# Optimization experiments

Hardware: AMD Instinct MI355X
Metric: run time of the kernel (lower is better)

Reference implementation:

```python
"""Hybrid bidirectional encoder layer (DEPTH layers) with parallel head groups.

Per layer (sandwich RMSNorm around every sub-layer):
  h += 1/2 * post(SwiGLU_1(pre(h)))                       macaron half-step FFN
  h += post(W_o [norm(NA heads) | norm(dilated heads)])   parallel token mixers over one combined q/k/v projection
  h += 1/2 * post(SwiGLU_2(pre(h)))                       macaron half-step FFN
  h += post(sigmoid(pre(h) W_g) * (p[i] W_p))             per-layer input embedding
Token mixer A: 2-D neighbourhood attention on a (ROWS x GRID_W) grid, window min(8,ROWS) x 16 clamped
  at the borders, learned 2-D relative position bias.
Token mixer B: LongNet mixture of dilated sliding windows (128,1),(512,4),(2048,16), bidirectional,
  rotary positions, branches merged by their softmax denominators.
Inputs: x (BATCH, SEQ, D_MODEL) f32, p (DEPTH, BATCH, SEQ, 256) f32, per-layer weights stacked on DEPTH.
Output: (BATCH, SEQ, D_MODEL).
"""
import jax, jax.numpy as jnp
from jax import lax
import numpy as np

D_MODEL = 2048
BATCH = 2
SEQ = 8192
DEPTH = 1

GRID_W = 64
HEAD_DIM = 128
N_HEADS = D_MODEL // HEAD_DIM
N_HEADS_NA = N_HEADS // 4
N_HEADS_DIL = N_HEADS - N_HEADS_NA
W_NA = N_HEADS_NA * HEAD_DIM
W_DIL = N_HEADS_DIL * HEAD_DIM
NA_ROWS = 8
NA_COLS = 16
NA_QCOLS = 16
NA_KCOLS = NA_QCOLS + NA_COLS
DIL_PAIRS = ((128, 1), (512, 4), (2048, 16))
D_FF = 5632
PLE_DIM = 256
ROPE_THETA = 10000.0
EPS = 1e-6
NEG = -1e30


def _rmsnorm(x, g):
    xf = x.astype(jnp.float32)
    y = xf * lax.rsqrt(jnp.mean(xf * xf, axis=-1, keepdims=True) + EPS) * g.astype(jnp.float32)
    return y.astype(x.dtype)


def _swiglu(u, w_gate, w_up, w_down):
    return (jax.nn.silu(u @ w_gate) * (u @ w_up)) @ w_down


def _rope(t):
    S, hd = t.shape[2], t.shape[3]
    inv = jnp.float32(ROPE_THETA) ** (-jnp.arange(0, hd, 2, dtype=jnp.float32) / hd)
    ang = jnp.arange(S, dtype=jnp.float32)[:, None] * inv[None, :]
    cos, sin = jnp.cos(ang), jnp.sin(ang)
    tf = t.astype(jnp.float32)
    t1, t2 = tf[..., : hd // 2], tf[..., hd // 2:]
    return jnp.concatenate([t1 * cos - t2 * sin, t2 * cos + t1 * sin], axis=-1).astype(t.dtype)


def _na_indices(rows):
    kr = min(NA_ROWS, rows)
    n_cb = GRID_W // NA_QCOLS
    r = np.arange(rows)
    rs = np.clip(r - kr // 2, 0, rows - kr)
    krow = rs[:, None] + np.arange(kr)[None, :]
    cb0 = np.arange(n_cb) * NA_QCOLS
    kcs = np.clip(cb0 - NA_COLS // 2, 0, GRID_W - NA_KCOLS)
    kcol = kcs[:, None] + np.arange(NA_KCOLS)[None, :]
    qcol = cb0[:, None] + np.arange(NA_QCOLS)[None, :]
    qs = np.clip(qcol - NA_COLS // 2, 0, GRID_W - NA_COLS)
    tok = krow[:, None, :, None] * GRID_W + kcol[None, :, None, :]
    col_ok = (kcol[:, None, :] >= qs[:, :, None]) & (kcol[:, None, :] < qs[:, :, None] + NA_COLS)
    col_ok = np.broadcast_to(col_ok[:, :, None, :], (n_cb, NA_QCOLS, kr, NA_KCOLS)).reshape(n_cb, NA_QCOLS, kr * NA_KCOLS)
    dr = krow - r[:, None] + NA_ROWS - 1
    dc = np.clip(kcol[:, None, :] - qcol[:, :, None] + NA_COLS - 1, 0, 2 * NA_COLS - 2)
    return kr, n_cb, tok, col_ok, dr, dc


def _neighborhood_attention(q, k, v, rpb):
    B, H, S, hd = q.shape
    rows = S // GRID_W
    kr, n_cb, tok, col_ok, dr, dc = _na_indices(rows)
    nk = kr * NA_KCOLS
    qb = q.reshape(B, H, rows, n_cb, NA_QCOLS, hd)
    flat = tok.reshape(-1)
    kb = jnp.take(k, flat, axis=2).reshape(B, H, rows, n_cb, nk, hd)
    vb = jnp.take(v, flat, axis=2).reshape(B, H, rows, n_cb, nk, hd)
    bias = rpb[:, dr[:, None, None, :, None], dc[None, :, :, None, :]]
    bias = bias.reshape(H, rows, n_cb, NA_QCOLS, nk).astype(jnp.float32)
    s = jnp.einsum('bhrcqd,bhrckd->bhrcqk', qb, kb).astype(jnp.float32) * (hd ** -0.5) + bias[None]
    s = jnp.where(col_ok, s, NEG)
    pr = jax.nn.softmax(s, axis=-1)
    o = jnp.einsum('bhrcqk,bhrckd->bhrcqd', pr.astype(v.dtype), vb)
    return o.reshape(B, H, S, hd)


def _dilated_branch(q, k, v, window, dil):
    B, H, S, hd = q.shape
    half = window // (2 * dil)
    blk = half
    L = S // dil
    nb = -(-L // blk)
    Lp = nb * blk

    def fold(t):
        return t.reshape(B, H, L, dil, hd).transpose(0, 1, 3, 2, 4)

    def kwin(t):
        tp = jnp.pad(t, ((0, 0), (0, 0), (0, 0), (blk, Lp - L + blk), (0, 0))).reshape(B, H, dil, nb + 2, blk, hd)
        return jnp.concatenate([tp[:, :, :, :-2], tp[:, :, :, 1:-1], tp[:, :, :, 2:]], axis=4)

    qb = jnp.pad(fold(q), ((0, 0), (0, 0), (0, 0), (0, Lp - L), (0, 0))).reshape(B, H, dil, nb, blk, hd)
    kb, vb = kwin(fold(k)), kwin(fold(v))
    m_q = np.arange(nb)[:, None] * blk + np.arange(blk)[None, :]
    m_k = np.arange(nb)[:, None] * blk - blk + np.arange(3 * blk)[None, :]
    mk = m_k[:, None, :]
    valid = (np.abs(mk - m_q[:, :, None]) <= half) & (mk >= 0) & (mk < L)
    s = jnp.einsum('bhrnqd,bhrnkd->bhrnqk', qb, kb).astype(jnp.float32) * (hd ** -0.5)
    s = jnp.where(valid, s, NEG)
    mx = jnp.max(s, axis=-1, keepdims=True)
    e = jnp.exp(s - mx)
    den = jnp.sum(e, axis=-1, keepdims=True)
    o = jnp.einsum('bhrnqk,bhrnkd->bhrnqd', e, vb.astype(jnp.float32)) / den
    lse = (mx + jnp.log(den))[..., 0]
    o = o.reshape(B, H, dil, Lp, hd)[:, :, :, :L].transpose(0, 1, 3, 2, 4).reshape(B, H, S, hd)
    lse = lse.reshape(B, H, dil, Lp)[:, :, :, :L].transpose(0, 1, 3, 2).reshape(B, H, S)
    return o, lse


def _dilated_mixture(q, k, v):
    res = [_dilated_branch(q, k, v, w, d) for (w, d) in DIL_PAIRS]
    o_all = jnp.stack([r[0] for r in res], axis=0)
    wts = jax.nn.softmax(jnp.stack([r[1] for r in res], axis=0), axis=0)
    return jnp.einsum('pbhs,pbhsd->bhsd', wts, o_all).astype(q.dtype)


def _mixer(u, w_qkv, na_rpb, out_g, w_o):
    B, S, _ = u.shape
    qkv = u @ w_qkv
    cuts = np.cumsum([W_NA, W_NA, W_NA, W_DIL, W_DIL])
    qa, ka, va, qd, kd, vd = jnp.split(qkv, cuts, axis=-1)

    def heads(t):
        return t.reshape(B, S, -1, HEAD_DIM).transpose(0, 2, 1, 3)

    o_na = _neighborhood_attention(heads(qa), heads(ka), heads(va), na_rpb)
    o_dil = _dilated_mixture(_rope(heads(qd)), _rope(heads(kd)), heads(vd))
    o = jnp.concatenate([o_na, o_dil], axis=1).astype(jnp.float32)
    o = o * lax.rsqrt(jnp.mean(o * o, axis=-1, keepdims=True) + EPS)
    o = o.transpose(0, 2, 1, 3).reshape(B, S, D_MODEL) * out_g.astype(jnp.float32)
    return o.astype(u.dtype) @ w_o


def setup_inputs(seed: int = 0) -> dict:
    key = jax.random.key(seed)
    ks = jax.random.split(key, 24)
    D = D_MODEL
    f32 = jnp.float32

    def nrm(k, shape, scale):
        return jax.random.normal(k, shape, f32) * scale

    def gain(k):
        return 1.0 + 0.05 * jax.random.normal(k, (DEPTH, D), f32)

    return {
        "x": nrm(ks[0], (BATCH, SEQ, D), 1.0),
        "p": nrm(ks[1], (DEPTH, BATCH, SEQ, PLE_DIM), 1.0),
        "ffn1_pre_g": gain(ks[2]),
        "ffn1_w_gate": nrm(ks[3], (DEPTH, D, D_FF), D ** -0.5),
        "ffn1_w_up": nrm(ks[4], (DEPTH, D, D_FF), D ** -0.5),
        "ffn1_w_down": nrm(ks[5], (DEPTH, D_FF, D), D_FF ** -0.5),
        "ffn1_post_g": gain(ks[6]),
        "mix_pre_g": gain(ks[7]),
        "w_qkv": nrm(ks[8], (DEPTH, D, 3 * D), D ** -0.5),
        "na_rpb": nrm(ks[9], (DEPTH, N_HEADS_NA, 2 * NA_ROWS - 1, 2 * NA_COLS - 1), 0.1),
        "out_g": gain(ks[10]),
        "w_o": nrm(ks[11], (DEPTH, D, D), D ** -0.5),
        "mix_post_g": gain(ks[12]),
        "ffn2_pre_g": gain(ks[13]),
        "ffn2_w_gate": nrm(ks[14], (DEPTH, D, D_FF), D ** -0.5),
        "ffn2_w_up": nrm(ks[15], (DEPTH, D, D_FF), D ** -0.5),
        "ffn2_w_down": nrm(ks[16], (DEPTH, D_FF, D), D_FF ** -0.5),
        "ffn2_post_g": gain(ks[17]),
        "ple_pre_g": gain(ks[18]),
        "w_ple_gate": nrm(ks[19], (DEPTH, D, D), D ** -0.5),
        "w_ple_proj": nrm(ks[20], (DEPTH, PLE_DIM, D), PLE_DIM ** -0.5),
        "ple_post_g": gain(ks[21]),
    }


def reference(x, p, ffn1_pre_g, ffn1_w_gate, ffn1_w_up, ffn1_w_down, ffn1_post_g,
              mix_pre_g, w_qkv, na_rpb, out_g, w_o, mix_post_g,
              ffn2_pre_g, ffn2_w_gate, ffn2_w_up, ffn2_w_down, ffn2_post_g,
              ple_pre_g, w_ple_gate, w_ple_proj, ple_post_g):
    h = x
    for i in range(DEPTH):
        f = _swiglu(_rmsnorm(h, ffn1_pre_g[i]), ffn1_w_gate[i], ffn1_w_up[i], ffn1_w_down[i])
        h = h + 0.5 * _rmsnorm(f, ffn1_post_g[i])
        m = _mixer(_rmsnorm(h, mix_pre_g[i]), w_qkv[i], na_rpb[i], out_g[i], w_o[i])
        h = h + _rmsnorm(m, mix_post_g[i])
        f = _swiglu(_rmsnorm(h, ffn2_pre_g[i]), ffn2_w_gate[i], ffn2_w_up[i], ffn2_w_down[i])
        h = h + 0.5 * _rmsnorm(f, ffn2_post_g[i])
        g = jax.nn.sigmoid(_rmsnorm(h, ple_pre_g[i]) @ w_ple_gate[i])
        h = h + _rmsnorm(g * (p[i] @ w_ple_proj[i]), ple_post_g[i])
    return h
```

## Files before the change

kernel.hip:

```cpp
#include <hip/hip_runtime.h>
#include <hip/hip_cooperative_groups.h>
#include <cstdio>
namespace cg = cooperative_groups;

#define LAS __attribute__((address_space(3)))
typedef unsigned short bf16_t;
typedef short bf16x8 __attribute__((ext_vector_type(8)));
typedef short s16x4 __attribute__((ext_vector_type(4)));
typedef float f32x4 __attribute__((ext_vector_type(4)));
typedef float f32x16 __attribute__((ext_vector_type(16)));
typedef unsigned u32x4 __attribute__((ext_vector_type(4)));
typedef unsigned u32x2 __attribute__((ext_vector_type(2)));

constexpr int MTOK = 16384, SEQ = 8192, DM = 2048, DFF = 5632, NQKV = 6144, PLE = 256;
constexpr float EPS = 1e-6f;
constexpr float LOG2E = 1.4426950408889634f, LN2 = 0.6931471805599453f;
constexpr float QSCALE = 0.088388347648318440f * 1.4426950408889634f;
constexpr float NEGBIG = -1e30f;

constexpr size_t OFF_W1A = 0;
constexpr size_t OFF_W1B = OFF_W1A + (size_t)11264 * 2048 * 2;
constexpr size_t OFF_WQKV = OFF_W1B + (size_t)2048 * 5632 * 2;
constexpr size_t OFF_WPG = OFF_WQKV;
constexpr size_t OFF_WPP = OFF_WQKV + (size_t)2048 * 2048 * 2;
constexpr size_t OFF_WO = OFF_WQKV + (size_t)6144 * 2048 * 2;
constexpr size_t OFF_ROPE = OFF_WO + (size_t)2048 * 2048 * 2;
constexpr size_t OFF_PBF = OFF_ROPE + (size_t)8192 * 64 * 4 * 2;
constexpr size_t OFF_LSE = OFF_PBF + (size_t)MTOK * 256 * 2;
constexpr size_t OFF_RS = OFF_LSE + (size_t)3 * MTOK * 12 * 4;
constexpr size_t OFF_HB = OFF_RS + (size_t)MTOK * 4;
constexpr size_t OFF_F = OFF_HB + (size_t)MTOK * 2048 * 2;
constexpr size_t OFF_PP = OFF_F + (size_t)MTOK * 2048 * 2;
constexpr size_t OFF_X = OFF_PP + (size_t)MTOK * 2048 * 2;
constexpr size_t OBR_BYTES = (size_t)MTOK * 1536 * 2;
constexpr size_t OFF_BAR = OFF_X + (size_t)MTOK * 6144 * 2;
constexpr size_t WS_END = OFF_BAR + 16384;
static_assert(OFF_F + 2 * OBR_BYTES <= OFF_X && OBR_BYTES + (size_t)MTOK * 512 * 2 <= (size_t)MTOK * DM * 4, "attention scratch must fit in F+PP and d_out");
__device__ __forceinline__ bf16_t* obr_base(unsigned char* ws_, unsigned char* outb, int p) { return (bf16_t*)(p < 2 ? ws_ + OFF_F + (size_t)p * OBR_BYTES : outb); }
__device__ __forceinline__ bf16_t* ona_base(unsigned char* outb) { return (bf16_t*)(outb + OBR_BYTES); }
static_assert(WS_END <= (size_t)512 * 1024 * 1024, "workspace");

struct Params { const float* in[22]; float* out; unsigned char* ws; };

__device__ __forceinline__ unsigned cvt_pk_bf16(float lo, float hi) { unsigned r; asm volatile("v_cvt_pk_bf16_f32 %0, %1, %2" : "=v"(r) : "v"(lo), "v"(hi)); return r; }
__device__ __forceinline__ float bf_lo(unsigned w) { return __uint_as_float(w << 16); }
__device__ __forceinline__ float bf_hi(unsigned w) { return __uint_as_float(w & 0xffff0000u); }
__device__ __forceinline__ float wave_sum(float v) {
#pragma unroll
    for (int o = 1; o < 64; o <<= 1) v += __shfl_xor(v, o);
    return v;
}
__device__ __forceinline__ int fresh_tid() { int t = threadIdx.x; asm volatile("" : "+v"(t)); return t; }
__device__ __forceinline__ float fast_rcp(float x) { return __builtin_amdgcn_rcpf(x); }
__device__ __forceinline__ float fast_exp2(float x) { return __builtin_amdgcn_exp2f(x); }

namespace pg8 {
constexpr int BM = 256, BK = 64, HALF = 128, HTB = HALF * BK * 2, STAGE_BYTES = 8 * HTB, NXCD = 8, WGM = 8;
__device__ __forceinline__ int lds_byte(int r, int c) { const int st = (r >> 4) * 2 + (c >> 5), rr = r & 15, cc = c & 31, ob = rr * 64 + cc * 2; return st * 1024 + (ob ^ (((ob >> 9) & 1) << 5)); }
__device__ __forceinline__ void stage_rc(int b, int& R, int& C) { const int st = b / 1024, sb = b % 1024, swz = sb ^ (((sb >> 9) & 1) << 5); R = (st >> 1) * 16 + swz / 64; C = (st & 1) * 32 + (swz % 64) / 2; }
__device__ __forceinline__ int perm32(int rho) { const int n = rho >> 4, i = rho & 15; return 8 * (i >> 2) + 4 * n + (i & 3); }
struct Unit { int pm, pn; };
struct Gemm { const bf16_t* A; const bf16_t* Bt; int M, N, K; };
struct StaticOrder {
    int nM, nN, nwg, G, c;
    __device__ void init(int M, int N, int G_, int c_) { nM = M / BM; nN = N / BM; nwg = nM * nN; G = G_; c = c_; }
    __device__ bool next(int i, Unit& u) const {
        const long L = (long)i * G + c; if (L >= nwg) return false;
        int wgid = (int)L; { const int q = nwg / NXCD, r = nwg % NXCD, xcd = wgid % NXCD, off = wgid / NXCD; wgid = (xcd < r ? xcd * (q + 1) : r * (q + 1) + (xcd - r) * q) + off; }
        const int nig = WGM * nN, gid = wgid / nig, fm = gid * WGM, gsz = (nM - fm) < WGM ? (nM - fm) : WGM;
        u.pm = fm + ((wgid % nig) % gsz); u.pn = (wgid % nig) / gsz; return true;
    }
};

template <class Epi>
__device__ __forceinline__ void gemm_phase(LAS unsigned char* lds, const Gemm g, const StaticOrder& S, const Epi& E) {
    const int tid = fresh_tid(), wid = __builtin_amdgcn_readfirstlane(tid >> 6), lane = tid & 63, wr = wid >> 2, wc = wid & 3, fr = lane & 15, fq = lane >> 4;
    const int K = g.K, nt = K / BK;
    unsigned voffA[2], voffB[2];
#pragma unroll
    for (int i = 0; i < 2; ++i) { int R, C; stage_rc(tid * 16 + i * 8192, R, C); const int Rb = (R & ~31) + perm32(R & 31);
        voffA[i] = (unsigned)(R * K + C) * 2u; voffB[i] = (unsigned)(Rb * K + C) * 2u; }
    const size_t kstep = (size_t)(BK * 2);
    const size_t hstep = (size_t)HALF * K * 2;
    const size_t tstep = 2 * hstep;
    const unsigned ldsw = (unsigned)wid * 1024u;
    const int aoff = lds_byte(wr * 64 + fr, fq * 8), boff = lds_byte(wc * 32 + fr, fq * 8);
#define PG8_SA(b, h) (((b) * 2 + (h)) * HTB)
#define PG8_SB(b, h) ((4 + (b) * 2 + (h)) * HTB)
#define PG8_STAGE(bufoff, gbase, voff) do { _Pragma("unroll") for (int _i = 0; _i < 2; ++_i) \
        __builtin_amdgcn_global_load_lds((const unsigned*)((const char*)(gbase) + (voff)[_i]), (LAS unsigned*)(lds + (bufoff) + ldsw + _i * 8192), 16, 0, 0); } while (0)
#define PG8_LDA(dst, b, h) do { _Pragma("unroll") for (int m = 0; m < 4; ++m) _Pragma("unroll") for (int k = 0; k < 2; ++k) dst[m][k] = *(const LAS bf16x8*)(lds + PG8_SA(b, h) + aoff + m * 2048 + k * 1024); } while (0)
#define PG8_LDB(dst, b, h) do { _Pragma("unroll") for (int n = 0; n < 2; ++n) _Pragma("unroll") for (int k = 0; k < 2; ++k) dst[n][k] = *(const LAS bf16x8*)(lds + PG8_SB(b, h) + boff + n * 2048 + k * 1024); } while (0)
#define PG8_MMA(ai, bj, At, Bt) do { __builtin_amdgcn_s_setprio(1); _Pragma("unroll") for (int m = 0; m < 4; ++m) _Pragma("unroll") for (int n = 0; n < 2; ++n) _Pragma("unroll") for (int k = 0; k < 2; ++k) \
        acc[ai][bj][m][n] = __builtin_amdgcn_mfma_f32_16x16x32_bf16(Bt[n][k], At[m][k], acc[ai][bj][m][n], 0, 0, 0); __builtin_amdgcn_s_setprio(0); } while (0)
#define PG8_WAIT_V(n) asm volatile("s_waitcnt vmcnt(" #n ")" ::: "memory")
#define PG8_WAIT_L(n) asm volatile("s_waitcnt lgkmcnt(" #n ")" ::: "memory")
#define PG8_BAR __builtin_amdgcn_s_barrier()
#define PG8_SCHED __builtin_amdgcn_sched_barrier(0)
    Unit cur, nxt; int ui = 0;
    if (!S.next(0, cur)) return;
    f32x4 acc[2][2][4][2];
#pragma unroll
    for (int a = 0; a < 2; ++a)
#pragma unroll
        for (int b = 0; b < 2; ++b)
#pragma unroll
            for (int m = 0; m < 4; ++m)
#pragma unroll
                for (int n = 0; n < 2; ++n) acc[a][b][m][n] = (f32x4){0.f, 0.f, 0.f, 0.f};
    bf16x8 At[4][2], B0[2][2], B1[2][2];
    const char* cA = (const char*)g.A + (size_t)cur.pm * tstep; const char* cB = (const char*)g.Bt + (size_t)cur.pn * tstep;
    PG8_STAGE(PG8_SB(0, 0), cB, voffB); PG8_STAGE(PG8_SA(0, 0), cA, voffA); PG8_STAGE(PG8_SB(0, 1), cB + hstep, voffB); PG8_STAGE(PG8_SA(0, 1), cA + hstep, voffA);
    if (wr == 1) PG8_BAR;
    PG8_WAIT_V(4); PG8_BAR;
    PG8_STAGE(PG8_SB(1, 0), cB + kstep, voffB); PG8_STAGE(PG8_SA(1, 0), cA + kstep, voffA); PG8_STAGE(PG8_SB(1, 1), cB + hstep + kstep, voffB);
    PG8_WAIT_V(6); PG8_BAR;
    for (;;) {
        const bool has_next = S.next(ui + 1, nxt);
        const char* nA = has_next ? (const char*)g.A + (size_t)nxt.pm * tstep : cA; const char* nB = has_next ? (const char*)g.Bt + (size_t)nxt.pn * tstep : cB;
        for (int t = 0; t < nt; t += 2) {
            const bool last = (t == nt - 2);
            const char* a1 = cA + (size_t)(t + 1) * kstep;
            const char* a2 = last ? nA : cA + (size_t)(t + 2) * kstep; const char* b2 = last ? nB : cB + (size_t)(t + 2) * kstep;
            const char* a3 = a2 + kstep; const char* b3 = b2 + kstep;
            PG8_LDB(B0, 0, 0); PG8_SCHED; PG8_LDA(At, 0, 0); PG8_STAGE(PG8_SA(1, 1), a1 + hstep, voffA);
            PG8_WAIT_L(8); PG8_BAR; PG8_WAIT_L(0); PG8_MMA(0, 0, At, B0); PG8_BAR; PG8_SCHED;
            PG8_LDB(B1, 0, 1); PG8_STAGE(PG8_SB(0, 0), b2, voffB);
            PG8_BAR; PG8_WAIT_L(0); PG8_MMA(0, 1, At, B1); PG8_BAR;
            PG8_LDA(At, 0, 1); PG8_STAGE(PG8_SA(0, 0), a2, voffA);
            PG8_BAR; PG8_WAIT_L(0); PG8_MMA(1, 0, At, B0); PG8_BAR; PG8_SCHED;
            PG8_STAGE(PG8_SB(0, 1), b2 + hstep, voffB);
            PG8_WAIT_V(6); PG8_BAR; PG8_MMA(1, 1, At, B1); PG8_BAR;
            PG8_LDB(B0, 1, 0); PG8_SCHED; PG8_LDA(At, 1, 0); PG8_STAGE(PG8_SA(0, 1), a2 + hstep, voffA);
            PG8_WAIT_L(8); PG8_BAR; PG8_WAIT_L(0); PG8_MMA(0, 0, At, B0); PG8_BAR; PG8_SCHED;
            PG8_LDB(B1, 1, 1); PG8_STAGE(PG8_SB(1, 0), b3, voffB);
            PG8_BAR; PG8_WAIT_L(0); PG8_MMA(0, 1, At, B1); PG8_BAR;
            PG8_LDA(At, 1, 1); PG8_STAGE(PG8_SA(1, 0), a3, voffA);
            PG8_BAR; PG8_WAIT_L(0); PG8_MMA(1, 0, At, B0); PG8_BAR; PG8_SCHED;
            PG8_STAGE(PG8_SB(1, 1), b3 + hstep, voffB);
            PG8_WAIT_V(6); PG8_BAR; PG8_MMA(1, 1, At, B1); PG8_BAR;
        }
        E(acc, cur, wr, wc, fr, fq);
        if (!has_next) break;
#pragma unroll
        for (int a = 0; a < 2; ++a)
#pragma unroll
            for (int b = 0; b < 2; ++b)
#pragma unroll
                for (int m = 0; m < 4; ++m)
#pragma unroll
                    for (int n = 0; n < 2; ++n) acc[a][b][m][n] = (f32x4){0.f, 0.f, 0.f, 0.f};
        cur = nxt; cA = nA; cB = nB; ++ui;
    }
    PG8_WAIT_V(0);
    if (wr == 0) PG8_BAR;
    PG8_BAR;
#undef PG8_SA
#undef PG8_SB
#undef PG8_STAGE
#undef PG8_LDA
#undef PG8_LDB
#undef PG8_MMA
#undef PG8_WAIT_V
#undef PG8_WAIT_L
#undef PG8_BAR
#undef PG8_SCHED
}

__device__ __forceinline__ u32x4 pack8(f32x4 v0, f32x4 v1) { u32x4 w; w.x = cvt_pk_bf16(v0[0], v0[1]); w.y = cvt_pk_bf16(v0[2], v0[3]); w.z = cvt_pk_bf16(v1[0], v1[1]); w.w = cvt_pk_bf16(v1[2], v1[3]); return w; }

struct EpiPlain {
    bf16_t* O; int ldc;
    __device__ __forceinline__ void operator()(const f32x4 (&acc)[2][2][4][2], const Unit& u, int wr, int wc, int fr, int fq) const {
        const int row0 = u.pm * BM + wr * 64 + fr, col0 = u.pn * BM + wc * 32 + 8 * fq;
#pragma unroll
        for (int ai = 0; ai < 2; ++ai)
#pragma unroll
            for (int m = 0; m < 4; ++m) { bf16_t* rowp = O + (size_t)(row0 + ai * HALF + m * 16) * ldc + col0;
#pragma unroll
                for (int bj = 0; bj < 2; ++bj) *(u32x4*)(rowp + bj * HALF) = pack8(acc[ai][bj][m][0], acc[ai][bj][m][1]); }
    }
};
struct EpiSwiglu {
    bf16_t* O; const float* rs;
    __device__ __forceinline__ void operator()(const f32x4 (&acc)[2][2][4][2], const Unit& u, int wr, int wc, int fr, int fq) const {
        const int row0 = u.pm * BM + wr * 64 + fr, col0 = u.pn * HALF + wc * 32 + 8 * fq;
#pragma unroll
        for (int ai = 0; ai < 2; ++ai)
#pragma unroll
            for (int m = 0; m < 4; ++m) { bf16_t* rowp = O + (size_t)(row0 + ai * HALF + m * 16) * DFF + col0;
                const float r = rs[row0 + ai * HALF + m * 16], r2 = r * r;
                f32x4 h0, h1;
#pragma unroll
                for (int j = 0; j < 4; ++j) {
                    const float g0 = acc[ai][0][m][0][j], g1 = acc[ai][0][m][1][j];
                    h0[j] = g0 * r2 * fast_rcp(1.0f + fast_exp2(g0 * (-LOG2E * r))) * acc[ai][1][m][0][j];
                    h1[j] = g1 * r2 * fast_rcp(1.0f + fast_exp2(g1 * (-LOG2E * r))) * acc[ai][1][m][1][j]; }
                *(u32x4*)rowp = pack8(h0, h1); }
    }
};
struct EpiQkv {
    bf16_t* O; const float* rc; const float* rs; const float* rowsc;
    __device__ __forceinline__ void operator()(const f32x4 (&acc)[2][2][4][2], const Unit& u, int wr, int wc, int fr, int fq) const {
        const int row0 = u.pm * BM + wr * 64 + fr;
        if (u.pn >= 6 && u.pn < 18) {
            const int d0 = 32 * (wc & 1) + 8 * fq, col1 = u.pn * BM + HALF * (wc >> 1) + d0;
            const float sc = (u.pn < 12) ? QSCALE : 1.0f;
#pragma unroll
            for (int ai = 0; ai < 2; ++ai)
#pragma unroll
                for (int m = 0; m < 4; ++m) { const int row = row0 + ai * HALF + m * 16; const int pos = row & (SEQ - 1); const float scr_ = sc * rowsc[row];
                    const f32x4 c0 = *(const f32x4*)(rc + pos * 64 + d0), c1 = *(const f32x4*)(rc + pos * 64 + d0 + 4);
                    const f32x4 s0 = *(const f32x4*)(rs + pos * 64 + d0), s1 = *(const f32x4*)(rs + pos * 64 + d0 + 4);
                    const f32x4 a0 = acc[ai][0][m][0], a1 = acc[ai][0][m][1], b0 = acc[ai][1][m][0], b1 = acc[ai][1][m][1];
                    const f32x4 o10 = (a0 * c0 - b0 * s0) * scr_, o11 = (a1 * c1 - b1 * s1) * scr_;
                    const f32x4 o20 = (b0 * c0 + a0 * s0) * scr_, o21 = (b1 * c1 + a1 * s1) * scr_;
                    bf16_t* rowp = O + (size_t)row * NQKV + col1;
                    *(u32x4*)rowp = pack8(o10, o11); *(u32x4*)(rowp + 64) = pack8(o20, o21); }
        } else {
            const int col0 = u.pn * BM + wc * 32 + 8 * fq; const float sc = (u.pn < 2) ? QSCALE : 1.0f;
#pragma unroll
            for (int ai = 0; ai < 2; ++ai)
#pragma unroll
                for (int m = 0; m < 4; ++m) { bf16_t* rowp = O + (size_t)(row0 + ai * HALF + m * 16) * NQKV + col0; const float scr_ = sc * rowsc[row0 + ai * HALF + m * 16];
#pragma unroll
                    for (int bj = 0; bj < 2; ++bj) *(u32x4*)(rowp + bj * HALF) = pack8(acc[ai][bj][m][0] * scr_, acc[ai][bj][m][1] * scr_); }
        }
    }
};
struct EpiPle {
    bf16_t* O; const bf16_t* PP; const float* rs;
    __device__ __forceinline__ void operator()(const f32x4 (&acc)[2][2][4][2], const Unit& u, int wr, int wc, int fr, int fq) const {
        const int row0 = u.pm * BM + wr * 64 + fr, col0 = u.pn * BM + wc * 32 + 8 * fq;
#pragma unroll
        for (int ai = 0; ai < 2; ++ai)
#pragma unroll
            for (int m = 0; m < 4; ++m) { const size_t ro = (size_t)(row0 + ai * HALF + m * 16) * DM + col0; const float nr = -LOG2E * rs[row0 + ai * HALF + m * 16];
#pragma unroll
                for (int bj = 0; bj < 2; ++bj) {
                    const u32x4 pw = *(const u32x4*)(PP + ro + bj * HALF);
                    const float pv[8] = {bf_lo(pw.x), bf_hi(pw.x), bf_lo(pw.y), bf_hi(pw.y), bf_lo(pw.z), bf_hi(pw.z), bf_lo(pw.w), bf_hi(pw.w)};
                    f32x4 t0, t1;
#pragma unroll
                    for (int j = 0; j < 4; ++j) {
                        t0[j] = fast_rcp(1.0f + fast_exp2(acc[ai][bj][m][0][j] * nr)) * pv[j];
                        t1[j] = fast_rcp(1.0f + fast_exp2(acc[ai][bj][m][1][j] * nr)) * pv[4 + j]; }
                    *(u32x4*)(O + ro + bj * HALF) = pack8(t0, t1); } }
    }
};
}

struct CvtDesc { const float* W0; const float* W1; bf16_t* Bt; int K, Nsrc, nslots, mode; const float* gk; };
struct CvtPos { int k0, s0, c0; const float* W; };
__device__ __forceinline__ CvtPos cvt_pos(const CvtDesc& d, int item) {
    const int nblk = d.nslots >> 5, kb = item / nblk, nb = item - kb * nblk; CvtPos p; p.k0 = 64 * kb; p.s0 = 32 * nb; p.W = d.W0; p.c0 = p.s0;
    if (d.mode == 1) { const int tile = p.s0 >> 8, bj = (p.s0 >> 7) & 1, q = p.s0 & 127; p.W = bj ? d.W1 : d.W0; p.c0 = tile * 128 + q; }
    else if (d.mode == 2) { const int pn = p.s0 >> 8; if (pn >= 6 && pn < 18) { const int bj = (p.s0 >> 7) & 1, q = p.s0 & 127; p.c0 = pn * 256 + 128 * (q >> 6) + 64 * bj + (q & 63); } }
    return p;
}
__device__ __forceinline__ void cvt_load(const CvtDesc& d, const CvtPos& p, f32x4 (&v)[8], int lane) {
    const int rr8 = lane >> 3, c4 = (lane & 7) * 4;
    const float* src = p.W + (size_t)(p.k0 + rr8) * d.Nsrc + p.c0 + c4;
#pragma unroll
    for (int i = 0; i < 8; ++i) v[i] = __builtin_nontemporal_load((const f32x4*)(src + (size_t)(8 * i) * d.Nsrc));
}
__device__ __forceinline__ void cvt_store(const CvtDesc& d, const CvtPos& p, f32x4 (&v)[8], LAS float* scr, int lane) {
    const int rr8 = lane >> 3, c4 = (lane & 7) * 4, k0 = p.k0, s0 = p.s0;
    if (d.gk) {
#pragma unroll
        for (int i = 0; i < 8; ++i) v[i] *= d.gk[k0 + 8 * i + rr8]; }
#pragma unroll
    for (int i = 0; i < 8; ++i) { LAS float* wp = scr + (8 * i + rr8) * 33 + c4; wp[0] = v[i][0]; wp[1] = v[i][1]; wp[2] = v[i][2]; wp[3] = v[i][3]; }
    asm volatile("s_waitcnt lgkmcnt(0)" ::: "memory");
    const int c = lane & 7;
#pragma unroll
    for (int j = 0; j < 4; ++j) { const int n = (lane >> 3) + 8 * j; const LAS float* s = scr + (8 * c) * 33 + n;
        u32x4 o; o.x = cvt_pk_bf16(s[0 * 33], s[1 * 33]); o.y = cvt_pk_bf16(s[2 * 33], s[3 * 33]); o.z = cvt_pk_bf16(s[4 * 33], s[5 * 33]); o.w = cvt_pk_bf16(s[6 * 33], s[7 * 33]);
        *(u32x4*)(d.Bt + (size_t)(s0 + n) * d.K + k0 + 8 * c) = o; }
    asm volatile("s_waitcnt lgkmcnt(0)" ::: "memory");
}
__device__ __forceinline__ void cvt_run(const CvtDesc& d, LAS unsigned char* lds, int wg, int nwg) {
    const int tid = fresh_tid(), wid = tid >> 6, lane = tid & 63, gw = wg * 8 + wid, NGW = nwg * 8; LAS float* scr = (LAS float*)(lds + wid * 8704);
    const int nitems = (d.K >> 6) * (d.nslots >> 5);
    int it = gw; if (it >= nitems) return;
    f32x4 vN[8]; CvtPos pN = cvt_pos(d, it); cvt_load(d, pN, vN, lane);
    for (; it < nitems; it += NGW) {
        f32x4 v[8]; const CvtPos p = pN;
#pragma unroll
        for (int i = 0; i < 8; ++i) v[i] = vN[i];
        if (it + NGW < nitems) { pN = cvt_pos(d, it + NGW); cvt_load(d, pN, vN, lane); }
        cvt_store(d, p, v, scr, lane);
    }
}

template <int MODE>
__device__ __forceinline__ void rowwise_phase(const float* xin, bf16_t* hb, const bf16_t* f, const float* gpost, float alpha, float* rsout, float* fout, int wg, int nwg) {
    const int tid = fresh_tid(), lane = tid & 63, gw = wg * 8 + (tid >> 6), NGW = nwg * 8;
    constexpr bool XIN = (MODE == 0 || MODE == 1), HASF = (MODE != 0);
    f32x4 xN[8]; u32x2 hN[8], fN[8];
#define ROW_LOAD(r_) do { \
        if (XIN) { const f32x4* xp_ = (const f32x4*)(xin + (size_t)(r_) * DM) + lane; _Pragma("unroll") for (int j = 0; j < 8; ++j) xN[j] = __builtin_nontemporal_load(xp_ + 64 * j); } \
        else { const u32x2* hp_ = (const u32x2*)(hb + (size_t)(r_) * DM) + lane; _Pragma("unroll") for (int j = 0; j < 8; ++j) hN[j] = hp_[64 * j]; } \
        if (HASF) { const u32x2* fp_ = (const u32x2*)(f + (size_t)(r_) * DM) + lane; _Pragma("unroll") for (int j = 0; j < 8; ++j) fN[j] = fp_[64 * j]; } } while (0)
    if (gw < MTOK) ROW_LOAD(gw);
    for (int row = gw; row < MTOK; row += NGW) {
        f32x4 h[8]; u32x2 fw[8];
#pragma unroll
        for (int j = 0; j < 8; ++j) { if (XIN) h[j] = xN[j]; else h[j] = (f32x4){bf_lo(hN[j].x), bf_hi(hN[j].x), bf_lo(hN[j].y), bf_hi(hN[j].y)}; if (HASF) fw[j] = fN[j]; }
        const int nrow = row + NGW;
        if (nrow < MTOK) ROW_LOAD(nrow);
        if (HASF) {
            f32x4 fv[8]; float ss = 0.f;
#pragma unroll
            for (int j = 0; j < 8; ++j) { const u32x2 w = fw[j]; fv[j] = (f32x4){bf_lo(w.x), bf_hi(w.x), bf_lo(w.y), bf_hi(w.y)};
                ss += (fv[j][0] * fv[j][0] + fv[j][1] * fv[j][1]) + (fv[j][2] * fv[j][2] + fv[j][3] * fv[j][3]); }
            ss = wave_sum(ss);
            const float rs = alpha * __frsqrt_rn(ss * (1.0f / DM) + EPS);
#pragma unroll
            for (int j = 0; j < 8; ++j) { const f32x4 g = ((const f32x4*)gpost)[lane + 64 * j]; h[j] += fv[j] * g * rs; }
        }
        if (MODE == 2) {
            f32x4* op = (f32x4*)(fout + (size_t)row * DM) + lane;
#pragma unroll
            for (int j = 0; j < 8; ++j) __builtin_nontemporal_store(h[j], op + 64 * j);
        } else {
            float s2 = 0.f;
#pragma unroll
            for (int j = 0; j < 8; ++j) s2 += (h[j][0] * h[j][0] + h[j][1] * h[j][1]) + (h[j][2] * h[j][2] + h[j][3] * h[j][3]);
            s2 = wave_sum(s2);
            if (lane == 0) rsout[row] = __frsqrt_rn(s2 * (1.0f / DM) + EPS);
            u32x2* up = (u32x2*)(hb + (size_t)row * DM) + lane;
#pragma unroll
            for (int j = 0; j < 8; ++j) { u32x2 w; w.x = cvt_pk_bf16(h[j][0], h[j][1]); w.y = cvt_pk_bf16(h[j][2], h[j][3]); up[64 * j] = w; }
        }
    }
#undef ROW_LOAD
}

#define KSWZ(row, colB) ((row) * 256 + ((colB) ^ (((row) & 7) << 4)))
#define SBAR() __builtin_amdgcn_sched_barrier(0)
__device__ __forceinline__ int crow(int r, int hi) { return (r & 3) + 8 * (r >> 2) + 4 * hi; }
__device__ __forceinline__ int v_st(int k, int c) { const int kk = (k & ~0xC) | ((k & 4) << 1) | ((k & 8) >> 1); return ((kk >> 3) * 4 + (c >> 5)) * 512 + ((kk & 7) * 32 + (c & 31)) * 2; }
__device__ __forceinline__ int v_rd_base(int lane) { return ((lane & 3) << 3) | (((lane >> 2) & 3) << 6) | (((lane >> 4) & 1) << 5) | (((lane >> 5) & 1) << 8); }
constexpr int v_rd_off(int d0, int ks, int half) { return d0 * 512 + ks * 4096 + half * 2048; }
template <int OFF> __device__ __forceinline__ s16x4 tr_read(int vb) {
    s16x4 r; asm volatile("ds_read_b64_tr_b16 %0, %1 offset:%2" : "=&v"(r) : "v"(vb), "i"(OFF) : "memory"); return r;
}
template <int D0> __device__ __forceinline__ void pv_one(f32x16& od, int vb, bf16x8 pa0, bf16x8 pa1, bf16x8 pa2, bf16x8 pa3) {
    const s16x4 l0 = tr_read<v_rd_off(D0, 0, 0)>(vb), h0 = tr_read<v_rd_off(D0, 0, 1)>(vb), l1 = tr_read<v_rd_off(D0, 1, 0)>(vb), h1 = tr_read<v_rd_off(D0, 1, 1)>(vb);
    const s16x4 l2 = tr_read<v_rd_off(D0, 2, 0)>(vb), h2 = tr_read<v_rd_off(D0, 2, 1)>(vb), l3 = tr_read<v_rd_off(D0, 3, 0)>(vb), h3 = tr_read<v_rd_off(D0, 3, 1)>(vb);
    asm volatile("s_waitcnt lgkmcnt(0)" ::: "memory"); SBAR();
#define PK(L, H) (bf16x8){L[0], L[1], L[2], L[3], H[0], H[1], H[2], H[3]}
    od = __builtin_amdgcn_mfma_f32_32x32x16_bf16(pa0, PK(l0, h0), od, 0, 0, 0);
    od = __builtin_amdgcn_mfma_f32_32x32x16_bf16(pa1, PK(l1, h1), od, 0, 0, 0);
    od = __builtin_amdgcn_mfma_f32_32x32x16_bf16(pa2, PK(l2, h2), od, 0, 0, 0);
    od = __builtin_amdgcn_mfma_f32_32x32x16_bf16(pa3, PK(l3, h3), od, 0, 0, 0);
#undef PK
}
__device__ __forceinline__ void qkt(f32x16& p0, f32x16& p1, const LAS unsigned char* Ks, const LAS unsigned char* qL, int r32, int hi) {
    p0 = f32x16{}; p1 = f32x16{};
#pragma unroll
    for (int d0 = 0; d0 < 8; ++d0) { const int cb = (d0 * 16 + hi * 8) * 2;
        const bf16x8 b0 = *(const LAS bf16x8*)(Ks + KSWZ(r32, cb));
        const bf16x8 b1 = *(const LAS bf16x8*)(Ks + KSWZ(32 + r32, cb));
        const bf16x8 q = *(const LAS bf16x8*)(qL + d0 * 1024);
        p0 = __builtin_amdgcn_mfma_f32_32x32x16_bf16(b0, q, p0, 0, 0, 0);
        p1 = __builtin_amdgcn_mfma_f32_32x32x16_bf16(b1, q, p1, 0, 0, 0); }
}
__device__ __forceinline__ void softmax_tile(f32x16& p0, f32x16& p1, float& m_reg, float& l_reg, float& alpha, bf16x8& pa0, bf16x8& pa1, bf16x8& pa2, bf16x8& pa3) {
    float pmax = p0[0];
#pragma unroll
    for (int r = 1; r < 16; ++r) pmax = fmaxf(pmax, p0[r]);
#pragma unroll
    for (int r = 0; r < 16; ++r) pmax = fmaxf(pmax, p1[r]);
    { auto rr = __builtin_amdgcn_permlane32_swap(__float_as_uint(pmax), __float_as_uint(pmax), false, false);
      pmax = fmaxf(__uint_as_float(rr[0]), __uint_as_float(rr[1])); }
    const float mn = (pmax > m_reg + 8.0f) ? pmax : m_reg;
    alpha = fast_exp2(m_reg - mn); m_reg = mn;
#pragma unroll
    for (int r = 0; r < 16; ++r) { p0[r] = fast_exp2(p0[r] - mn); p1[r] = fast_exp2(p1[r] - mn); }
    float ps = 0.f;
#pragma unroll
    for (int r = 0; r < 16; ++r) ps += p0[r];
#pragma unroll
    for (int r = 0; r < 16; ++r) ps += p1[r];
    { auto rr = __builtin_amdgcn_permlane32_swap(__float_as_uint(ps), __float_as_uint(ps), false, false);
      ps = __uint_as_float(rr[0]) + __uint_as_float(rr[1]); }
    l_reg = l_reg * alpha + ps;
#define PK4(P, BASE, OUT) do { unsigned a0 = cvt_pk_bf16(P[BASE + 0], P[BASE + 1]), a1 = cvt_pk_bf16(P[BASE + 2], P[BASE + 3]);   \
    unsigned b0 = cvt_pk_bf16(P[BASE + 4], P[BASE + 5]), b1 = cvt_pk_bf16(P[BASE + 6], P[BASE + 7]);                              \
    auto r0 = __builtin_amdgcn_permlane32_swap(a0, b0, false, false); auto r1 = __builtin_amdgcn_permlane32_swap(a1, b1, false, false); \
    u32x4 w = {r0[0], r1[0], r0[1], r1[1]}; OUT = *reinterpret_cast<bf16x8*>(&w); } while (0)
    PK4(p0, 0, pa0); PK4(p0, 8, pa1); PK4(p1, 0, pa2); PK4(p1, 8, pa3);
#undef PK4
}

constexpr int ATT_NA_ITEMS = 256, ATT_ITEMS = 256 + 2304;
struct AttItem { int isNA, b, h, dil, rr, n0, nbk, qoff, koff, voff, br, nb4, canmerge; };
__device__ __forceinline__ void att_decode(int item, AttItem& it) {
    it.nb4 = 1; it.canmerge = 0;
    if (item < ATT_NA_ITEMS) { it.isNA = 1; it.b = item >> 7; it.h = (item >> 5) & 3; it.dil = 1; it.rr = 0; it.n0 = 4 * (item & 31); it.nbk = 128; it.br = 0;
        it.qoff = it.h * 128; it.koff = 512 + it.h * 128; it.voff = 1024 + it.h * 128; }
    else { const int id = item - ATT_NA_ITEMS; it.isNA = 0; it.br = id / 768; int rem = id - it.br * 768; it.b = rem / 384; rem -= it.b * 384; it.h = rem >> 5; const int rg = rem & 31;
        const int lg = 2 * it.br, lgpr = 5 - lg, gm = (1 << lgpr) - 1;
        it.dil = 1 << lg; it.rr = rg >> lgpr; it.n0 = 4 * (rg & gm); it.nbk = 128 >> lg; it.canmerge = ((rg & gm) != gm) ? 1 : 0;
        it.qoff = 1536 + it.h * 128; it.koff = 3072 + it.h * 128; it.voff = 4608 + it.h * 128; }
}
__device__ __forceinline__ int att_tlo(const AttItem& it) { return it.isNA ? min(max(it.n0 - 4, 0), 120) : max(it.n0 - 1, 0); }
__device__ __forceinline__ void attn_phase(unsigned char* ws_, unsigned char* outb, const float* rpb, LAS unsigned char* lds, int wg, int nwg) {
    const int tid = fresh_tid(), wid = __builtin_amdgcn_readfirstlane(tid >> 6), lane = tid & 63, r32 = lane & 31, hi = lane >> 5;
    const bf16_t* qkv = (const bf16_t*)(ws_ + OFF_X);
    LAS unsigned char* V_lds = lds; LAS unsigned char* K_lds = lds + 32768;
    LAS float* wsf = (LAS float*)(lds + 65536) + wid * 64; LAS float* li_l = wsf; LAS float* al_l = wsf + 32;
    LAS unsigned char* oL = lds + 69888 + wid * 8192;
    LAS unsigned char* qL = oL + lane * 16;
    LAS float* rpbL = (LAS float*)(lds + 65536 + 2048);
    const int sr = tid >> 4, sc = (tid & 15) * 8, vst0 = v_st(sr, sc), vst1 = v_st(32 + sr, sc);
    const int kst0 = KSWZ(sr, sc * 2), kst1 = KSWZ(32 + sr, sc * 2);
    const int vrd = v_rd_base(lane);
    const int qb = wid >> 1, half = wid & 1, iq = 32 * half + r32;
    int vw = wg;
    int gj = -1;
    if (vw >= ATT_NA_ITEMS) return;
    AttItem cur;
#define NEXT_ITEM(ok) do { ok = true; if (gj > 8) { vw += nwg; gj = -1; } \
        if (vw >= ATT_NA_ITEMS) ok = false; \
        else if (gj < 0) { att_decode(vw, cur); gj = 0; } \
        else { att_decode(ATT_NA_ITEMS + 9 * vw + gj, cur); if (cur.canmerge && gj + 1 <= 8) cur.nb4 = 2; gj += cur.nb4; } } while (0)
    bf16x8 qreg[8], ak0, ak1, av0, av1, bk0, bk1, bv0, bv1;
#define LOADQ(it, nq_) do { const bf16_t* qp_ = qkv + ((size_t)(it).b * SEQ + (size_t)((64 * (nq_) + iq) * (it).dil + (it).rr)) * NQKV + (it).qoff + hi * 8; \
        _Pragma("unroll") for (int d0 = 0; d0 < 8; ++d0) qreg[d0] = *(const bf16x8*)(qp_ + d0 * 16); } while (0)
#define SLOAD(S, it, tt) do { const bf16_t* b_ = qkv + (size_t)(it).b * SEQ * NQKV; \
        const size_t t0_ = (size_t)((64 * (tt) + sr) * (it).dil + (it).rr) * NQKV, t1_ = (size_t)((64 * (tt) + 32 + sr) * (it).dil + (it).rr) * NQKV; \
        S##k0 = *(const bf16x8*)(b_ + t0_ + (it).koff + sc); S##k1 = *(const bf16x8*)(b_ + t1_ + (it).koff + sc); \
        S##v0 = *(const bf16x8*)(b_ + t0_ + (it).voff + sc); S##v1 = *(const bf16x8*)(b_ + t1_ + (it).voff + sc); } while (0)
#define SWRITE(S, bf) do { *(LAS bf16x8*)(V_lds + (bf) * 16384 + vst0) = S##v0; *(LAS bf16x8*)(V_lds + (bf) * 16384 + vst1) = S##v1; \
        *(LAS bf16x8*)(K_lds + (bf) * 16384 + kst0) = S##k0; *(LAS bf16x8*)(K_lds + (bf) * 16384 + kst1) = S##k1; } while (0)
#define FINALIZE(nq_) do { \
        bf16_t* ob_; int ostr_; \
        if (isNA) { ob_ = ona_base(outb) + (size_t)b_it * SEQ * 512 + h_it * 128; ostr_ = 512; } \
        else { ob_ = obr_base(ws_, outb, br_it) + (size_t)b_it * SEQ * 1536 + h_it * 128; ostr_ = 1536; } \
        if (!isNA && hi == 0) ((float*)(ws_ + OFF_LSE))[((size_t)br_it * MTOK + (size_t)b_it * SEQ + (size_t)((64 * (nq_) + iq) * dil + rr)) * 12 + h_it] = (m_reg + __log2f(l_reg)) * LN2; \
        if (hi == 0) li_l[r32] = l_reg; \
        asm volatile("s_waitcnt lgkmcnt(0)" ::: "memory"); \
        _Pragma("unroll") for (int r = 0; r < 16; ++r) { const int cr = crow(r, hi); const float rl = fast_rcp(li_l[cr]); \
            LAS bf16_t* op = (LAS bf16_t*)(oL + cr * 256) + r32; \
            _Pragma("unroll") for (int d0 = 0; d0 < 4; ++d0) op[d0 * 32] = (bf16_t)(cvt_pk_bf16(o[d0][r] * rl, 0.f) & 0xffffu); } \
        asm volatile("s_waitcnt lgkmcnt(0)" ::: "memory"); \
        { bf16_t* orow = ob_ + (size_t)((64 * (nq_) + 32 * half + (lane >> 4)) * dil + rr) * ostr_ + (lane & 15) * 8; \
          const size_t ostep = (size_t)4 * dil * ostr_; \
          _Pragma("unroll 2") for (int i = 0; i < 8; ++i) { const int c = lane + 64 * i; *(u32x4*)(orow + i * ostep) = *(const LAS u32x4*)(oL + (c >> 4) * 256 + (c & 15) * 16); } } \
        asm volatile("s_waitcnt lgkmcnt(0)" ::: "memory"); } while (0)
    bool ok0; NEXT_ITEM(ok0);
    LOADQ(cur, cur.n0 + qb); SLOAD(a, cur, att_tlo(cur)); SLOAD(b, cur, att_tlo(cur) + 1);
    for (;;) {
        const bool isNA = cur.isNA != 0; const int dil = cur.dil, rr = cur.rr, n0 = cur.n0, b_it = cur.b, h_it = cur.h, br_it = cur.br, nb4 = cur.nb4;
        int nq = n0 + qb;
        int lo_w, hi_w, t_hi; const int t_lo = att_tlo(cur);
        if (isNA) { const int rs = min(max(nq - 4, 0), 120); lo_w = rs; hi_w = rs + 7; t_hi = min(max(n0 - 1, 0), 120) + 7;
            for (int i = tid; i < 561; i += 512) rpbL[i] = (i >= 48 && i < 513) ? rpb[h_it * 465 + i - 48] * LOG2E : 0.f; }
        else { lo_w = nq - 1; hi_w = nq + 1; t_hi = min(n0 + 4 * nb4, cur.nbk - 1); }
#pragma unroll
        for (int d0 = 0; d0 < 8; ++d0) *(LAS bf16x8*)(qL + d0 * 1024) = qreg[d0];
        SWRITE(a, 0); __syncthreads();
        float m_reg = NEGBIG, l_reg = 0.f; f32x16 o[4] = {};
#define TILE_BODY(tt, buf) do {                                                                                                                 \
            if (nb4 == 2 && (tt) == hi_w + 1 && nq < n0 + 4) {     \
                FINALIZE(nq); nq += 4; lo_w = nq - 1; hi_w = nq + 1; LOADQ(cur, nq);                                                            \
                _Pragma("unroll") for (int d0 = 0; d0 < 8; ++d0) *(LAS bf16x8*)(qL + d0 * 1024) = qreg[d0];                                     \
                m_reg = NEGBIG; l_reg = 0.f; _Pragma("unroll") for (int d = 0; d < 4; ++d) o[d] = f32x16{};                                     \
            }                                                                                                                                   \
            if ((tt) >= lo_w && (tt) <= hi_w) {                                                                                                 \
                f32x16 p0, p1;                                                                                                                  \
                qkt(p0, p1, K_lds + (buf) * 16384, qL, r32, hi);                                                                               \
                if (isNA) {                                                                                                                     \
                    int qs = min(max(iq - 8, 0), 48) - 4 * hi; asm volatile("" : "+v"(qs));     \
                    const LAS float* bp = rpbL + 48 + ((tt) - nq + 7) * 31 + 15 - iq + 4 * hi;                                                  \
                    float bv[16];                                                                                                               \
                    _Pragma("unroll") for (int r = 0; r < 16; ++r) { const int k0 = (r & 3) + 8 * (r >> 2); bv[r] = bp[k0]; }     \
                    _Pragma("unroll") for (int r = 0; r < 16; ++r) { const int k0 = (r & 3) + 8 * (r >> 2);                                     \
                        const float a0 = p0[r] + bv[r]; p0[r] = ((unsigned)(k0 - qs) < 16u) ? a0 : NEGBIG; }                                    \
                    asm volatile("" ::: "memory");                                                                                              \
                    _Pragma("unroll") for (int r = 0; r < 16; ++r) { const int k0 = (r & 3) + 8 * (r >> 2); bv[r] = bp[k0 + 32]; }              \
                    _Pragma("unroll") for (int r = 0; r < 16; ++r) { const int k1 = 32 + (r & 3) + 8 * (r >> 2);                                \
                        const float a1 = p1[r] + bv[r]; p1[r] = ((unsigned)(k1 - qs) < 16u) ? a1 : NEGBIG; }                                    \
                } else if ((tt) != nq) {                                                                                                        \
                    int thr = iq - 4 * hi; asm volatile("" : "+v"(thr));                                                                        \
                    if ((tt) < nq) {                                                                                                            \
                        _Pragma("unroll") for (int r = 0; r < 16; ++r) { const int k0 = (r & 3) + 8 * (r >> 2);                                 \
                            p0[r] = (k0 >= thr) ? p0[r] : NEGBIG; p1[r] = (k0 + 32 >= thr) ? p1[r] : NEGBIG; }                                  \
                    } else {                                                                                                                    \
                        _Pragma("unroll") for (int r = 0; r < 16; ++r) { const int k0 = (r & 3) + 8 * (r >> 2);                                 \
                            p0[r] = (k0 <= thr) ? p0[r] : NEGBIG; p1[r] = (k0 + 32 <= thr) ? p1[r] : NEGBIG; }                                  \
                    }                                                                                                                           \
                }                                                                                                                               \
                float alpha; bf16x8 pa0, pa1, pa2, pa3;                                                                                         \
                softmax_tile(p0, p1, m_reg, l_reg, alpha, pa0, pa1, pa2, pa3);                                                                  \
                if (__any(alpha < 1.f)) { if (hi == 0) al_l[r32] = alpha; asm volatile("s_waitcnt lgkmcnt(0)" ::: "memory");                    \
                    _Pragma("unroll") for (int r = 0; r < 16; ++r) { const float a = al_l[crow(r, hi)];                                         \
                        _Pragma("unroll") for (int d = 0; d < 4; ++d) o[d][r] *= a; } }                                                         \
                const int vb = (int)(size_t)(V_lds + (buf) * 16384) + vrd;                                                                      \
                pv_one<0>(o[0], vb, pa0, pa1, pa2, pa3); pv_one<1>(o[1], vb, pa0, pa1, pa2, pa3); pv_one<2>(o[2], vb, pa0, pa1, pa2, pa3); pv_one<3>(o[3], vb, pa0, pa1, pa2, pa3); \
            } } while (0)
        for (int tt = t_lo; tt <= t_hi; tt += 2) {
            if (tt + 2 <= t_hi) SLOAD(a, cur, tt + 2);
            TILE_BODY(tt, 0);
            if (tt + 1 <= t_hi) SWRITE(b, 1);
            __syncthreads();
            if (tt + 1 > t_hi) break;
            if (tt + 3 <= t_hi) SLOAD(b, cur, tt + 3);
            TILE_BODY(tt + 1, 1);
            if (tt + 2 <= t_hi) SWRITE(a, 0);
            __syncthreads();
        }
#undef TILE_BODY
        FINALIZE(nq);
        bool ok; NEXT_ITEM(ok);
        if (!ok) break;
        LOADQ(cur, cur.n0 + qb); SLOAD(a, cur, att_tlo(cur)); SLOAD(b, cur, att_tlo(cur) + 1);
    }
#undef NEXT_ITEM
#undef FINALIZE
#undef LOADQ
#undef SLOAD
#undef SWRITE
}

__device__ __forceinline__ void merge_phase(unsigned char* ws_, unsigned char* outb, const float* outg_, int wg, int nwg) {
    const int tid = fresh_tid(), lane = tid & 63, gw = wg * 8 + (tid >> 6), NGW = nwg * 8;
    const int h = lane >> 2, q = lane & 3;
    const float* outg = outg_ + h * 128 + q * 32;
    bf16_t* obuf = (bf16_t*)(ws_ + OFF_X);
    for (int tok = gw; tok < MTOK; tok += NGW) {
        float v[32];
        if (h < 4) {
            const u32x4* sp = (const u32x4*)(ona_base(outb) + (size_t)tok * 512 + h * 128 + q * 32);
#pragma unroll
            for (int c = 0; c < 4; ++c) { const u32x4 w = sp[c];
                v[8 * c + 0] = bf_lo(w.x); v[8 * c + 1] = bf_hi(w.x); v[8 * c + 2] = bf_lo(w.y); v[8 * c + 3] = bf_hi(w.y);
                v[8 * c + 4] = bf_lo(w.z); v[8 * c + 5] = bf_hi(w.z); v[8 * c + 6] = bf_lo(w.w); v[8 * c + 7] = bf_hi(w.w); }
        } else {
            const int hd = h - 4; const float* lse = (const float*)(ws_ + OFF_LSE);
            const float l0 = lse[((size_t)0 * MTOK + tok) * 12 + hd], l1 = lse[((size_t)1 * MTOK + tok) * 12 + hd], l2 = lse[((size_t)2 * MTOK + tok) * 12 + hd];
            const float mx = fmaxf(l0, fmaxf(l1, l2));
            float w0 = __expf(l0 - mx), w1 = __expf(l1 - mx), w2 = __expf(l2 - mx);
            const float inv = 1.0f / (w0 + w1 + w2); w0 *= inv; w1 *= inv; w2 *= inv;
#pragma unroll
            for (int i = 0; i < 32; ++i) v[i] = 0.f;
#pragma unroll
            for (int p = 0; p < 3; ++p) { const float wp = (p == 0) ? w0 : (p == 1 ? w1 : w2);
                const u32x4* sp = (const u32x4*)(obr_base(ws_, outb, p) + (size_t)tok * 1536 + hd * 128 + q * 32);
#pragma unroll
                for (int c = 0; c < 4; ++c) { const u32x4 w = sp[c];
                    v[8 * c + 0] += wp * bf_lo(w.x); v[8 * c + 1] += wp * bf_hi(w.x); v[8 * c + 2] += wp * bf_lo(w.y); v[8 * c + 3] += wp * bf_hi(w.y);
                    v[8 * c + 4] += wp * bf_lo(w.z); v[8 * c + 5] += wp * bf_hi(w.z); v[8 * c + 6] += wp * bf_lo(w.w); v[8 * c + 7] += wp * bf_hi(w.w); } }
        }
        float ss = 0.f;
#pragma unroll
        for (int i = 0; i < 32; ++i) ss += v[i] * v[i];
        ss += __shfl_xor(ss, 1); ss += __shfl_xor(ss, 2);
        const float rs = __frsqrt_rn(ss * (1.0f / 128.0f) + EPS);
        u32x4* dp = (u32x4*)(obuf + (size_t)tok * DM + h * 128 + q * 32);
#pragma unroll
        for (int c = 0; c < 4; ++c) { const f32x4 g0 = *(const f32x4*)(outg + 8 * c), g1 = *(const f32x4*)(outg + 8 * c + 4);
            u32x4 w; w.x = cvt_pk_bf16(v[8 * c + 0] * rs * g0[0], v[8 * c + 1] * rs * g0[1]); w.y = cvt_pk_bf16(v[8 * c + 2] * rs * g0[2], v[8 * c + 3] * rs * g0[3]);
            w.z = cvt_pk_bf16(v[8 * c + 4] * rs * g1[0], v[8 * c + 5] * rs * g1[1]); w.w = cvt_pk_bf16(v[8 * c + 6] * rs * g1[2], v[8 * c + 7] * rs * g1[3]);
            dp[c] = w; }
    }
}


#define XB_TMO      128
#define XB_XCNT(j)  (256  + 64 * (j))
#define XB_XSUB(j)  (1280 + 64 * (j))
#define XB_XGEN(j)  (2304 + 64 * (j))
#define XB_TOP      3328
#define XB_TOPGEN   3392
#define XCD_BAR_WORDS 3456
#define XB_SPIN_CAP (1u << 22)
__device__ __forceinline__ unsigned xb_ld(unsigned* p)              { return __hip_atomic_load(p, __ATOMIC_RELAXED, __HIP_MEMORY_SCOPE_AGENT); }
__device__ __forceinline__ unsigned xb_add(unsigned* p, unsigned v) { return __hip_atomic_fetch_add(p, v, __ATOMIC_RELAXED, __HIP_MEMORY_SCOPE_AGENT); }
__device__ __forceinline__ unsigned xb_xcc_id() { return (unsigned)__builtin_amdgcn_s_getreg((3 << 11) | 20) & 0xFu; }
#define XB_SPIN(cond, bar) do { unsigned _sp = 0; while (cond) { __builtin_amdgcn_s_sleep(1); \
    if ((++_sp & 255u) == 0u) { if (xb_ld(&(bar)[XB_TMO])) break; if (_sp > XB_SPIN_CAP) { atomicAdd(&(bar)[XB_TMO], 1u); break; } } } } while (0)
struct XcdBarrier { unsigned* bar; unsigned x; volatile LAS unsigned* st; };
__device__ __forceinline__ XcdBarrier xcd_barrier_post(unsigned* bar, volatile LAS unsigned* st) {
    XcdBarrier b; b.bar = bar; b.x = xb_xcc_id(); b.st = st;
    if (threadIdx.x == 0) (void)xb_add(&bar[XB_XCNT(b.x)], 1u);
    return b;
}
__device__ __forceinline__ void xcd_barrier_complete(unsigned* bar, unsigned x, unsigned& nloc, unsigned& nx) {
    const unsigned G = gridDim.x * gridDim.y * gridDim.z;
    unsigned sum, cnt, mine, sp = 0u;
    for (;;) {
        sum = 0u; cnt = 0u; mine = 0u;
#pragma unroll
        for (unsigned j = 0; j < 16; ++j) { const unsigned c = xb_ld(&bar[XB_XCNT(j)]); sum += c; cnt += (c > 0u) ? 1u : 0u; mine = (j == x) ? c : mine; }
        if (sum == G) break;
        __builtin_amdgcn_s_sleep(1);
        if ((++sp & 255u) == 0u) { if (xb_ld(&bar[XB_TMO])) break; if (sp > XB_SPIN_CAP) { atomicAdd(&bar[XB_TMO], 1u); break; } }
    }
    nloc = mine > 0u ? mine : 1u; nx = cnt > 0u ? cnt : 1u;
}
__device__ __forceinline__ void xcd_barrier(const XcdBarrier& b) {
    asm volatile("s_waitcnt vmcnt(0)" ::: "memory");
    __syncthreads();
    if (threadIdx.x == 0) {
        unsigned* bar = b.bar;
        __builtin_amdgcn_s_waitcnt(0);
        unsigned nloc = b.st[0], nx = b.st[1];
        if (nloc == 0u) { xcd_barrier_complete(bar, b.x, nloc, nx); b.st[0] = nloc; b.st[1] = nx; }
        const unsigned old = xb_add(&bar[XB_XSUB(b.x)], 1u);
        const unsigned gen = old / nloc;
        if (old + 1u == (gen + 1u) * nloc) {
            __builtin_amdgcn_fence(__ATOMIC_RELEASE, "agent");
            asm volatile("s_waitcnt vmcnt(0)" ::: "memory");
            const unsigned og = xb_add(&bar[XB_TOP], 1u);
            const unsigned tg = og / nx;
            if (og + 1u == (tg + 1u) * nx) xb_add(&bar[XB_TOPGEN], 1u);
            else XB_SPIN(xb_ld(&bar[XB_TOPGEN]) == tg, bar);
            __builtin_amdgcn_fence(__ATOMIC_ACQUIRE, "agent");
            xb_add(&bar[XB_XGEN(b.x)], 1u);
            asm volatile("s_waitcnt vmcnt(0)" ::: "memory");
        } else {
            XB_SPIN(xb_ld(&bar[XB_XGEN(b.x)]) == gen, bar);
            __builtin_amdgcn_fence(__ATOMIC_ACQUIRE, "agent");
            asm volatile("s_waitcnt vmcnt(0)" ::: "memory");
        }
    }
    __syncthreads();
}

#ifndef GEMM_REP
#define GEMM_REP 1
#endif
#ifndef ATT_REP
#define ATT_REP 1
#endif
#ifndef PHMASK
#define PHMASK 0xffffffffu
#endif
constexpr unsigned PH = PHMASK;
constexpr int LDS_XB = 69888 + 65536;
constexpr int LDS_BYTES = LDS_XB + 16;
typedef const __attribute__((address_space(4))) unsigned long long* kargp_t;
__device__ __forceinline__ unsigned long long karg_q(int i) { return *(volatile kargp_t)((kargp_t)__builtin_amdgcn_kernarg_segment_ptr() + i); }
#define GAS __attribute__((address_space(1)))
#define PIN(i) ((const float*)(const GAS float*)karg_q(i))
#define POUT ((float*)(GAS float*)karg_q(22))
#define PWS ((unsigned char*)(GAS unsigned char*)karg_q(23))
__global__ __launch_bounds__(512, 2) void fwd_megakernel(Params P) {
    extern __shared__ __attribute__((aligned(16))) unsigned char smem[];
    LAS unsigned char* lds = (LAS unsigned char*)smem;
    cg::grid_group grid = cg::this_grid();
    const int wg = blockIdx.x, nwg = gridDim.x;
    if (threadIdx.x < 4) ((LAS unsigned*)(lds + LDS_XB))[threadIdx.x] = 0u;
    __syncthreads();
    if (nwg == 0x7fffffff) grid.sync();
    const XcdBarrier xb = xcd_barrier_post((unsigned*)(PWS + OFF_BAR), (volatile LAS unsigned*)(lds + LDS_XB));
    unsigned char* ws = PWS;
    bf16_t* HB = (bf16_t*)(ws + OFF_HB); float* RS = (float*)(ws + OFF_RS); bf16_t* F = (bf16_t*)(ws + OFF_F); bf16_t* PPb = (bf16_t*)(ws + OFF_PP); bf16_t* X = (bf16_t*)(ws + OFF_X);
    pg8::StaticOrder S;

    if (PH & (1u << 0)) {
    { CvtDesc d{PIN(3), PIN(4), (bf16_t*)(ws + OFF_W1A), DM, DFF, 2 * DFF, 1, PIN(2)}; cvt_run(d, lds, wg, nwg); }
    { CvtDesc d{PIN(5), nullptr, (bf16_t*)(ws + OFF_W1B), DFF, DM, DM, 0, nullptr}; cvt_run(d, lds, wg, nwg); }
    { CvtDesc d{PIN(8), nullptr, (bf16_t*)(ws + OFF_WQKV), DM, NQKV, NQKV, 2, PIN(7)}; cvt_run(d, lds, wg, nwg); }
    { CvtDesc d{PIN(11), nullptr, (bf16_t*)(ws + OFF_WO), DM, DM, DM, 0, nullptr}; cvt_run(d, lds, wg, nwg); }
    { float* rc = (float*)(ws + OFF_ROPE); float* rsn = rc + SEQ * 64;
      for (int i = wg * 512 + fresh_tid(); i < SEQ * 64; i += nwg * 512) { const int pos = i >> 6, k = i & 63;
          const float inv = exp2f(-(float)k * (13.287712379549449f / 64.0f)); const float ang = (float)pos * inv;
          double rev = (double)ang * 0.15915494309189535; rev -= floor(rev); const float fr = (float)rev;
          rc[i] = __builtin_amdgcn_cosf(fr); rsn[i] = __builtin_amdgcn_sinf(fr); } }
    { const f32x4* pp = (const f32x4*)PIN(1); u32x2* po = (u32x2*)(ws + OFF_PBF);
      for (int i = wg * 512 + fresh_tid(); i < MTOK * PLE / 4; i += nwg * 512) { const f32x4 v = __builtin_nontemporal_load(pp + i); u32x2 w; w.x = cvt_pk_bf16(v[0], v[1]); w.y = cvt_pk_bf16(v[2], v[3]); po[i] = w; } }
    rowwise_phase<0>(PIN(0), HB, nullptr, nullptr, 0.f, RS, nullptr, wg, nwg);
    }
    xcd_barrier(xb);
    for (int rep_ = 0; rep_ < GEMM_REP; ++rep_) if (PH & (1u << 1)) {
    { pg8::Gemm g{HB, (const bf16_t*)(ws + OFF_W1A), MTOK, 2 * DFF, DM}; S.init(MTOK, 2 * DFF, nwg, wg); pg8::EpiSwiglu E{X, RS}; pg8::gemm_phase(lds, g, S, E); }
    }
    xcd_barrier(xb);
    for (int rep_ = 0; rep_ < GEMM_REP; ++rep_) if (PH & (1u << 2)) {
    { pg8::Gemm g{X, (const bf16_t*)(ws + OFF_W1B), MTOK, DM, DFF}; S.init(MTOK, DM, nwg, wg); pg8::EpiPlain E{F, DM}; pg8::gemm_phase(lds, g, S, E); }
    }
    xcd_barrier(xb);
    if (PH & (1u << 3)) {
    rowwise_phase<3>(nullptr, HB, F, PIN(6), 0.5f, RS, nullptr, wg, nwg);
    { CvtDesc d{PIN(14), PIN(15), (bf16_t*)(ws + OFF_W1A), DM, DFF, 2 * DFF, 1, PIN(13)}; cvt_run(d, lds, wg, nwg); }
    { CvtDesc d{PIN(16), nullptr, (bf16_t*)(ws + OFF_W1B), DFF, DM, DM, 0, nullptr}; cvt_run(d, lds, wg, nwg); }
    }
    xcd_barrier(xb);
    for (int rep_ = 0; rep_ < GEMM_REP; ++rep_) if (PH & (1u << 4)) {
    { pg8::Gemm g{HB, (const bf16_t*)(ws + OFF_WQKV), MTOK, NQKV, DM}; S.init(MTOK, NQKV, nwg, wg);
      pg8::EpiQkv E{X, (const float*)(ws + OFF_ROPE), (const float*)(ws + OFF_ROPE) + SEQ * 64, RS}; pg8::gemm_phase(lds, g, S, E); }
    }
    xcd_barrier(xb);
    for (int rep_ = 0; rep_ < ATT_REP; ++rep_) if (PH & (1u << 5)) {
    attn_phase(ws, (unsigned char*)POUT, PIN(9), lds, wg, nwg);
    }
    xcd_barrier(xb);
    if (PH & (1u << 6)) {
    merge_phase(ws, (unsigned char*)POUT, PIN(10), wg, nwg);
    { CvtDesc d{PIN(19), nullptr, (bf16_t*)(ws + OFF_WPG), DM, DM, DM, 0, PIN(18)}; cvt_run(d, lds, wg, nwg); }
    { CvtDesc d{PIN(20), nullptr, (bf16_t*)(ws + OFF_WPP), PLE, DM, DM, 0, nullptr}; cvt_run(d, lds, wg, nwg); }
    }
    xcd_barrier(xb);
    for (int rep_ = 0; rep_ < GEMM_REP; ++rep_) if (PH & (1u << 7)) {
    { pg8::Gemm g{X, (const bf16_t*)(ws + OFF_WO), MTOK, DM, DM}; S.init(MTOK, DM, nwg, wg); pg8::EpiPlain E{F, DM}; pg8::gemm_phase(lds, g, S, E); }
    }
    xcd_barrier(xb);
    if (PH & (1u << 8)) {
    rowwise_phase<3>(nullptr, HB, F, PIN(12), 1.0f, RS, nullptr, wg, nwg);
    }
    xcd_barrier(xb);
    for (int rep_ = 0; rep_ < GEMM_REP; ++rep_) if (PH & (1u << 9)) {
    { pg8::Gemm g{(const bf16_t*)(ws + OFF_PBF), (const bf16_t*)(ws + OFF_WPP), MTOK, DM, PLE}; S.init(MTOK, DM, nwg, wg); pg8::EpiPlain E{PPb, DM}; pg8::gemm_phase(lds, g, S, E); }
    __syncthreads();
    { pg8::Gemm g{HB, (const bf16_t*)(ws + OFF_W1A), MTOK, 2 * DFF, DM}; S.init(MTOK, 2 * DFF, nwg, wg); pg8::EpiSwiglu E{X, RS}; pg8::gemm_phase(lds, g, S, E); }
    }
    xcd_barrier(xb);
    for (int rep_ = 0; rep_ < GEMM_REP; ++rep_) if (PH & (1u << 10)) {
    { pg8::Gemm g{X, (const bf16_t*)(ws + OFF_W1B), MTOK, DM, DFF}; S.init(MTOK, DM, nwg, wg); pg8::EpiPlain E{F, DM}; pg8::gemm_phase(lds, g, S, E); }
    }
    xcd_barrier(xb);
    if (PH & (1u << 11)) {
    rowwise_phase<3>(nullptr, HB, F, PIN(17), 0.5f, RS, nullptr, wg, nwg);
    }
    xcd_barrier(xb);
    for (int rep_ = 0; rep_ < GEMM_REP; ++rep_) if (PH & (1u << 12)) {
    { pg8::Gemm g{HB, (const bf16_t*)(ws + OFF_WPG), MTOK, DM, DM}; S.init(MTOK, DM, nwg, wg); pg8::EpiPle E{F, PPb, RS}; pg8::gemm_phase(lds, g, S, E); }
    }
    xcd_barrier(xb);
    if (PH & (1u << 13)) {
    rowwise_phase<2>(nullptr, HB, F, PIN(21), 1.0f, nullptr, POUT, wg, nwg);
    }
}

extern "C" void kernel_launch(void* const* d_in, const int* in_sizes, int n_in, void* d_out, int out_size, void* d_ws, size_t ws_size, hipStream_t stream) {
    static int grid_blocks = 0;
    if (grid_blocks == 0) {
        if (n_in != 22 || ws_size < WS_END) { fprintf(stderr, "kernel_launch: unexpected n_in %d or ws_size %zu (< %zu)\n", n_in, ws_size, (size_t)WS_END); grid_blocks = -1; return; }
        int dev = 0, cus = 0, per_cu = 0;
        hipGetDevice(&dev);
        hipDeviceGetAttribute(&cus, hipDeviceAttributeMultiprocessorCount, dev);
        hipFuncSetAttribute((const void*)fwd_megakernel, hipFuncAttributeMaxDynamicSharedMemorySize, LDS_BYTES);
        hipOccupancyMaxActiveBlocksPerMultiprocessor(&per_cu, (const void*)fwd_megakernel, 512, LDS_BYTES);
        if (per_cu < 1) per_cu = 1;
        grid_blocks = cus * (per_cu > 1 ? 1 : per_cu);
        (void)hipGetLastError();
    }
    if (grid_blocks < 0) return;
    Params p{};
    for (int i = 0; i < 22; ++i) p.in[i] = (const float*)d_in[i];
    p.out = (float*)d_out; p.ws = (unsigned char*)d_ws;
    (void)hipMemsetAsync((unsigned char*)d_ws + OFF_BAR, 0, XCD_BAR_WORDS * 4, stream);
    void* args[] = {&p};
    hipError_t e = hipLaunchCooperativeKernel((const void*)fwd_megakernel, dim3(grid_blocks), dim3(512), args, LDS_BYTES, stream);
    if (e != hipSuccess) fprintf(stderr, "cooperative launch failed: %s (grid %d)\n", hipGetErrorString(e), grid_blocks);
}
```

Baseline: 3.125 ms.

## Split megakernel into two independent batch groups with per-group barriers

Partitions the persistent workgroups into two halves, one per batch element, and runs every layer stage on its own batch with barriers scoped to that half instead of grid-wide barriers. Weight conversions for later stages move off the critical path: group 1 converts them all up front while group 0 starts the first FFN GEMM, then group 0 waits on a flag. Separate buffers for the second FFN and PLE weights remove the mid-layer reconversion, and the PLE projection output reuses the QKV scratch. Nontemporal loads and stores become plain ones. The cost is smaller GEMMs per group, with possible tile-quantization and load imbalance, and a startup imbalance while group 1 converts weights.

```diff
diff --git a/kernel.hip b/kernel.hip
--- a/kernel.hip
+++ b/kernel.hip
@@ -18,27 +18,31 @@
 constexpr float QSCALE = 0.088388347648318440f * 1.4426950408889634f;
 constexpr float NEGBIG = -1e30f;
 
+constexpr size_t MiB = (size_t)1 << 20;
 constexpr size_t OFF_W1A = 0;
 constexpr size_t OFF_W1B = OFF_W1A + (size_t)11264 * 2048 * 2;
-constexpr size_t OFF_WQKV = OFF_W1B + (size_t)2048 * 5632 * 2;
-constexpr size_t OFF_WPG = OFF_WQKV;
-constexpr size_t OFF_WPP = OFF_WQKV + (size_t)2048 * 2048 * 2;
+constexpr size_t OFF_W2A = OFF_W1B + (size_t)2048 * 5632 * 2;
+constexpr size_t OFF_W2B = OFF_W2A + (size_t)11264 * 2048 * 2;
+constexpr size_t OFF_WQKV = OFF_W2B + (size_t)2048 * 5632 * 2;
 constexpr size_t OFF_WO = OFF_WQKV + (size_t)6144 * 2048 * 2;
-constexpr size_t OFF_ROPE = OFF_WO + (size_t)2048 * 2048 * 2;
+constexpr size_t OFF_WPG = OFF_WO + (size_t)2048 * 2048 * 2;
+constexpr size_t OFF_WPP = OFF_WPG + (size_t)2048 * 2048 * 2;
+constexpr size_t OFF_ROPE = OFF_WPP + (size_t)2048 * 256 * 2;
 constexpr size_t OFF_PBF = OFF_ROPE + (size_t)8192 * 64 * 4 * 2;
 constexpr size_t OFF_LSE = OFF_PBF + (size_t)MTOK * 256 * 2;
 constexpr size_t OFF_RS = OFF_LSE + (size_t)3 * MTOK * 12 * 4;
 constexpr size_t OFF_HB = OFF_RS + (size_t)MTOK * 4;
 constexpr size_t OFF_F = OFF_HB + (size_t)MTOK * 2048 * 2;
-constexpr size_t OFF_PP = OFF_F + (size_t)MTOK * 2048 * 2;
-constexpr size_t OFF_X = OFF_PP + (size_t)MTOK * 2048 * 2;
-constexpr size_t OBR_BYTES = (size_t)MTOK * 1536 * 2;
-constexpr size_t OFF_BAR = OFF_X + (size_t)MTOK * 6144 * 2;
-constexpr size_t WS_END = OFF_BAR + 16384;
-static_assert(OFF_F + 2 * OBR_BYTES <= OFF_X && OBR_BYTES + (size_t)MTOK * 512 * 2 <= (size_t)MTOK * DM * 4, "attention scratch must fit in F+PP and d_out");
-__device__ __forceinline__ bf16_t* obr_base(unsigned char* ws_, unsigned char* outb, int p) { return (bf16_t*)(p < 2 ? ws_ + OFF_F + (size_t)p * OBR_BYTES : outb); }
-__device__ __forceinline__ bf16_t* ona_base(unsigned char* outb) { return (bf16_t*)(outb + OBR_BYTES); }
+constexpr size_t OFF_X = OFF_F + (size_t)MTOK * 2048 * 2;
+constexpr size_t XG_BYTES = (size_t)SEQ * 6144 * 2;
+constexpr size_t OFF_BAR = OFF_X + 2 * XG_BYTES;
+constexpr size_t WS_END = OFF_BAR + 65536;
+constexpr size_t OBRG_BYTES = (size_t)SEQ * 1536 * 2;
+static_assert(OBRG_BYTES <= (size_t)SEQ * 2048 * 2 && 2 * OBRG_BYTES + (size_t)SEQ * 512 * 2 <= (size_t)SEQ * DM * 4, "attention scratch must fit in the batch's halves of F and d_out");
 static_assert(WS_END <= (size_t)512 * 1024 * 1024, "workspace");
+__device__ __forceinline__ bf16_t* obr_base(unsigned char* ws_, unsigned char* outb, int g, int p) {
+    return (bf16_t*)(p == 0 ? ws_ + OFF_F + (size_t)g * ((size_t)SEQ * 2048 * 2) : outb + (size_t)g * ((size_t)SEQ * DM * 4) + (size_t)(p - 1) * OBRG_BYTES); }
+__device__ __forceinline__ bf16_t* ona_base(unsigned char* outb, int g) { return (bf16_t*)(outb + (size_t)g * ((size_t)SEQ * DM * 4) + 2 * OBRG_BYTES); }
 
 struct Params { const float* in[22]; float* out; unsigned char* ws; };
 
@@ -262,7 +266,7 @@
     const int rr8 = lane >> 3, c4 = (lane & 7) * 4;
     const float* src = p.W + (size_t)(p.k0 + rr8) * d.Nsrc + p.c0 + c4;
 #pragma unroll
-    for (int i = 0; i < 8; ++i) v[i] = __builtin_nontemporal_load((const f32x4*)(src + (size_t)(8 * i) * d.Nsrc));
+    for (int i = 0; i < 8; ++i) v[i] = *(const f32x4*)(src + (size_t)(8 * i) * d.Nsrc);
 }
 __device__ __forceinline__ void cvt_store(const CvtDesc& d, const CvtPos& p, f32x4 (&v)[8], LAS float* scr, int lane) {
     const int rr8 = lane >> 3, c4 = (lane & 7) * 4, k0 = p.k0, s0 = p.s0;
@@ -294,21 +298,21 @@
 }
 
 template <int MODE>
-__device__ __forceinline__ void rowwise_phase(const float* xin, bf16_t* hb, const bf16_t* f, const float* gpost, float alpha, float* rsout, float* fout, int wg, int nwg) {
-    const int tid = fresh_tid(), lane = tid & 63, gw = wg * 8 + (tid >> 6), NGW = nwg * 8;
+__device__ __forceinline__ void rowwise_phase(const float* xin, bf16_t* hb, const bf16_t* f, const float* gpost, float alpha, float* rsout, float* fout, int wg, int nwg, int row0, int rowend) {
+    const int tid = fresh_tid(), lane = tid & 63, gw = row0 + wg * 8 + (tid >> 6), NGW = nwg * 8;
     constexpr bool XIN = (MODE == 0 || MODE == 1), HASF = (MODE != 0);
     f32x4 xN[8]; u32x2 hN[8], fN[8];
 #define ROW_LOAD(r_) do { \
-        if (XIN) { const f32x4* xp_ = (const f32x4*)(xin + (size_t)(r_) * DM) + lane; _Pragma("unroll") for (int j = 0; j < 8; ++j) xN[j] = __builtin_nontemporal_load(xp_ + 64 * j); } \
+        if (XIN) { const f32x4* xp_ = (const f32x4*)(xin + (size_t)(r_) * DM) + lane; _Pragma("unroll") for (int j = 0; j < 8; ++j) xN[j] = xp_[64 * j]; } \
         else { const u32x2* hp_ = (const u32x2*)(hb + (size_t)(r_) * DM) + lane; _Pragma("unroll") for (int j = 0; j < 8; ++j) hN[j] = hp_[64 * j]; } \
         if (HASF) { const u32x2* fp_ = (const u32x2*)(f + (size_t)(r_) * DM) + lane; _Pragma("unroll") for (int j = 0; j < 8; ++j) fN[j] = fp_[64 * j]; } } while (0)
-    if (gw < MTOK) ROW_LOAD(gw);
-    for (int row = gw; row < MTOK; row += NGW) {
+    if (gw < rowend) ROW_LOAD(gw);
+    for (int row = gw; row < rowend; row += NGW) {
         f32x4 h[8]; u32x2 fw[8];
 #pragma unroll
         for (int j = 0; j < 8; ++j) { if (XIN) h[j] = xN[j]; else h[j] = (f32x4){bf_lo(hN[j].x), bf_hi(hN[j].x), bf_lo(hN[j].y), bf_hi(hN[j].y)}; if (HASF) fw[j] = fN[j]; }
         const int nrow = row + NGW;
-        if (nrow < MTOK) ROW_LOAD(nrow);
+        if (nrow < rowend) ROW_LOAD(nrow);
         if (HASF) {
             f32x4 fv[8]; float ss = 0.f;
 #pragma unroll
@@ -322,7 +326,7 @@
         if (MODE == 2) {
             f32x4* op = (f32x4*)(fout + (size_t)row * DM) + lane;
 #pragma unroll
-            for (int j = 0; j < 8; ++j) __builtin_nontemporal_store(h[j], op + 64 * j);
+            for (int j = 0; j < 8; ++j) op[64 * j] = h[j];
         } else {
             float s2 = 0.f;
 #pragma unroll
@@ -407,9 +411,9 @@
         it.qoff = 1536 + it.h * 128; it.koff = 3072 + it.h * 128; it.voff = 4608 + it.h * 128; }
 }
 __device__ __forceinline__ int att_tlo(const AttItem& it) { return it.isNA ? min(max(it.n0 - 4, 0), 120) : max(it.n0 - 1, 0); }
-__device__ __forceinline__ void attn_phase(unsigned char* ws_, unsigned char* outb, const float* rpb, LAS unsigned char* lds, int wg, int nwg) {
+__device__ __forceinline__ void attn_phase(unsigned char* ws_, unsigned char* outb, const float* rpb, LAS unsigned char* lds, int wg, int nwg, int grp) {
     const int tid = fresh_tid(), wid = __builtin_amdgcn_readfirstlane(tid >> 6), lane = tid & 63, r32 = lane & 31, hi = lane >> 5;
-    const bf16_t* qkv = (const bf16_t*)(ws_ + OFF_X);
+    const bf16_t* qkv = (const bf16_t*)(ws_ + OFF_X + (size_t)grp * XG_BYTES);
     LAS unsigned char* V_lds = lds; LAS unsigned char* K_lds = lds + 32768;
     LAS float* wsf = (LAS float*)(lds + 65536) + wid * 64; LAS float* li_l = wsf; LAS float* al_l = wsf + 32;
     LAS unsigned char* oL = lds + 69888 + wid * 8192;
@@ -421,16 +425,16 @@
     const int qb = wid >> 1, half = wid & 1, iq = 32 * half + r32;
     int vw = wg;
     int gj = -1;
-    if (vw >= ATT_NA_ITEMS) return;
+    if (vw >= 128) return;
     AttItem cur;
 #define NEXT_ITEM(ok) do { ok = true; if (gj > 8) { vw += nwg; gj = -1; } \
-        if (vw >= ATT_NA_ITEMS) ok = false; \
-        else if (gj < 0) { att_decode(vw, cur); gj = 0; } \
-        else { att_decode(ATT_NA_ITEMS + 9 * vw + gj, cur); if (cur.canmerge && gj + 1 <= 8) cur.nb4 = 2; gj += cur.nb4; } } while (0)
+        if (vw >= 128) ok = false; \
+        else if (gj < 0) { att_decode(grp * 128 + vw, cur); gj = 0; } \
+        else { const int ix_ = 9 * vw + gj, br_ = ix_ / 384; att_decode(ATT_NA_ITEMS + br_ * 768 + grp * 384 + (ix_ - br_ * 384), cur); if (cur.canmerge && gj + 1 <= 8) cur.nb4 = 2; gj += cur.nb4; } } while (0)
     bf16x8 qreg[8], ak0, ak1, av0, av1, bk0, bk1, bv0, bv1;
-#define LOADQ(it, nq_) do { const bf16_t* qp_ = qkv + ((size_t)(it).b * SEQ + (size_t)((64 * (nq_) + iq) * (it).dil + (it).rr)) * NQKV + (it).qoff + hi * 8; \
+#define LOADQ(it, nq_) do { const bf16_t* qp_ = qkv + (size_t)((64 * (nq_) + iq) * (it).dil + (it).rr) * NQKV + (it).qoff + hi * 8; \
         _Pragma("unroll") for (int d0 = 0; d0 < 8; ++d0) qreg[d0] = *(const bf16x8*)(qp_ + d0 * 16); } while (0)
-#define SLOAD(S, it, tt) do { const bf16_t* b_ = qkv + (size_t)(it).b * SEQ * NQKV; \
+#define SLOAD(S, it, tt) do { const bf16_t* b_ = qkv; \
         const size_t t0_ = (size_t)((64 * (tt) + sr) * (it).dil + (it).rr) * NQKV, t1_ = (size_t)((64 * (tt) + 32 + sr) * (it).dil + (it).rr) * NQKV; \
         S##k0 = *(const bf16x8*)(b_ + t0_ + (it).koff + sc); S##k1 = *(const bf16x8*)(b_ + t1_ + (it).koff + sc); \
         S##v0 = *(const bf16x8*)(b_ + t0_ + (it).voff + sc); S##v1 = *(const bf16x8*)(b_ + t1_ + (it).voff + sc); } while (0)
@@ -438,8 +442,8 @@
         *(LAS bf16x8*)(K_lds + (bf) * 16384 + kst0) = S##k0; *(LAS bf16x8*)(K_lds + (bf) * 16384 + kst1) = S##k1; } while (0)
 #define FINALIZE(nq_) do { \
         bf16_t* ob_; int ostr_; \
-        if (isNA) { ob_ = ona_base(outb) + (size_t)b_it * SEQ * 512 + h_it * 128; ostr_ = 512; } \
-        else { ob_ = obr_base(ws_, outb, br_it) + (size_t)b_it * SEQ * 1536 + h_it * 128; ostr_ = 1536; } \
+        if (isNA) { ob_ = ona_base(outb, grp) + h_it * 128; ostr_ = 512; } \
+        else { ob_ = obr_base(ws_, outb, grp, br_it) + h_it * 128; ostr_ = 1536; } \
         if (!isNA && hi == 0) ((float*)(ws_ + OFF_LSE))[((size_t)br_it * MTOK + (size_t)b_it * SEQ + (size_t)((64 * (nq_) + iq) * dil + rr)) * 12 + h_it] = (m_reg + __log2f(l_reg)) * LN2; \
         if (hi == 0) li_l[r32] = l_reg; \
         asm volatile("s_waitcnt lgkmcnt(0)" ::: "memory"); \
@@ -526,22 +530,23 @@
 #undef SWRITE
 }
 
-__device__ __forceinline__ void merge_phase(unsigned char* ws_, unsigned char* outb, const float* outg_, int wg, int nwg) {
+__device__ __forceinline__ void merge_phase(unsigned char* ws_, unsigned char* outb, const float* outg_, int wg, int nwg, int grp) {
     const int tid = fresh_tid(), lane = tid & 63, gw = wg * 8 + (tid >> 6), NGW = nwg * 8;
     const int h = lane >> 2, q = lane & 3;
     const float* outg = outg_ + h * 128 + q * 32;
-    bf16_t* obuf = (bf16_t*)(ws_ + OFF_X);
-    for (int tok = gw; tok < MTOK; tok += NGW) {
+    bf16_t* obuf = (bf16_t*)(ws_ + OFF_X + (size_t)grp * XG_BYTES);
+    for (int tok = gw; tok < SEQ; tok += NGW) {
         float v[32];
         if (h < 4) {
-            const u32x4* sp = (const u32x4*)(ona_base(outb) + (size_t)tok * 512 + h * 128 + q * 32);
+            const u32x4* sp = (const u32x4*)(ona_base(outb, grp) + (size_t)tok * 512 + h * 128 + q * 32);
 #pragma unroll
             for (int c = 0; c < 4; ++c) { const u32x4 w = sp[c];
                 v[8 * c + 0] = bf_lo(w.x); v[8 * c + 1] = bf_hi(w.x); v[8 * c + 2] = bf_lo(w.y); v[8 * c + 3] = bf_hi(w.y);
                 v[8 * c + 4] = bf_lo(w.z); v[8 * c + 5] = bf_hi(w.z); v[8 * c + 6] = bf_lo(w.w); v[8 * c + 7] = bf_hi(w.w); }
         } else {
             const int hd = h - 4; const float* lse = (const float*)(ws_ + OFF_LSE);
-            const float l0 = lse[((size_t)0 * MTOK + tok) * 12 + hd], l1 = lse[((size_t)1 * MTOK + tok) * 12 + hd], l2 = lse[((size_t)2 * MTOK + tok) * 12 + hd];
+            const size_t gt = (size_t)grp * SEQ + tok;
+            const float l0 = lse[((size_t)0 * MTOK + gt) * 12 + hd], l1 = lse[((size_t)1 * MTOK + gt) * 12 + hd], l2 = lse[((size_t)2 * MTOK + gt) * 12 + hd];
             const float mx = fmaxf(l0, fmaxf(l1, l2));
             float w0 = __expf(l0 - mx), w1 = __expf(l1 - mx), w2 = __expf(l2 - mx);
             const float inv = 1.0f / (w0 + w1 + w2); w0 *= inv; w1 *= inv; w2 *= inv;
@@ -549,7 +554,7 @@
             for (int i = 0; i < 32; ++i) v[i] = 0.f;
 #pragma unroll
             for (int p = 0; p < 3; ++p) { const float wp = (p == 0) ? w0 : (p == 1 ? w1 : w2);
-                const u32x4* sp = (const u32x4*)(obr_base(ws_, outb, p) + (size_t)tok * 1536 + hd * 128 + q * 32);
+                const u32x4* sp = (const u32x4*)(obr_base(ws_, outb, grp, p) + (size_t)tok * 1536 + hd * 128 + q * 32);
 #pragma unroll
                 for (int c = 0; c < 4; ++c) { const u32x4 w = sp[c];
                     v[8 * c + 0] += wp * bf_lo(w.x); v[8 * c + 1] += wp * bf_hi(w.x); v[8 * c + 2] += wp * bf_lo(w.y); v[8 * c + 3] += wp * bf_hi(w.y);
@@ -583,14 +588,13 @@
 __device__ __forceinline__ unsigned xb_xcc_id() { return (unsigned)__builtin_amdgcn_s_getreg((3 << 11) | 20) & 0xFu; }
 #define XB_SPIN(cond, bar) do { unsigned _sp = 0; while (cond) { __builtin_amdgcn_s_sleep(1); \
     if ((++_sp & 255u) == 0u) { if (xb_ld(&(bar)[XB_TMO])) break; if (_sp > XB_SPIN_CAP) { atomicAdd(&(bar)[XB_TMO], 1u); break; } } } } while (0)
-struct XcdBarrier { unsigned* bar; unsigned x; volatile LAS unsigned* st; };
-__device__ __forceinline__ XcdBarrier xcd_barrier_post(unsigned* bar, volatile LAS unsigned* st) {
-    XcdBarrier b; b.bar = bar; b.x = xb_xcc_id(); b.st = st;
+struct XcdBarrier { unsigned* bar; unsigned x; volatile LAS unsigned* st; unsigned G; };
+__device__ __forceinline__ XcdBarrier xcd_barrier_post(unsigned* bar, volatile LAS unsigned* st, unsigned G) {
+    XcdBarrier b; b.bar = bar; b.x = xb_xcc_id(); b.st = st; b.G = G;
     if (threadIdx.x == 0) (void)xb_add(&bar[XB_XCNT(b.x)], 1u);
     return b;
 }
-__device__ __forceinline__ void xcd_barrier_complete(unsigned* bar, unsigned x, unsigned& nloc, unsigned& nx) {
-    const unsigned G = gridDim.x * gridDim.y * gridDim.z;
+__device__ __forceinline__ void xcd_barrier_complete(unsigned* bar, unsigned x, unsigned& nloc, unsigned& nx, const unsigned G) {
     unsigned sum, cnt, mine, sp = 0u;
     for (;;) {
         sum = 0u; cnt = 0u; mine = 0u;
@@ -609,7 +613,7 @@
         unsigned* bar = b.bar;
         __builtin_amdgcn_s_waitcnt(0);
         unsigned nloc = b.st[0], nx = b.st[1];
-        if (nloc == 0u) { xcd_barrier_complete(bar, b.x, nloc, nx); b.st[0] = nloc; b.st[1] = nx; }
+        if (nloc == 0u) { xcd_barrier_complete(bar, b.x, nloc, nx, b.G); b.st[0] = nloc; b.st[1] = nx; }
         const unsigned old = xb_add(&bar[XB_XSUB(b.x)], 1u);
         const unsigned gen = old / nloc;
         if (old + 1u == (gen + 1u) * nloc) {
@@ -657,84 +661,69 @@
     if (threadIdx.x < 4) ((LAS unsigned*)(lds + LDS_XB))[threadIdx.x] = 0u;
     __syncthreads();
     if (nwg == 0x7fffffff) grid.sync();
-    const XcdBarrier xb = xcd_barrier_post((unsigned*)(PWS + OFF_BAR), (volatile LAS unsigned*)(lds + LDS_XB));
+    const int grp = (wg & 7) >> 2, gi = ((wg >> 3) << 2) | (wg & 3), ng = nwg >> 1;
     unsigned char* ws = PWS;
-    bf16_t* HB = (bf16_t*)(ws + OFF_HB); float* RS = (float*)(ws + OFF_RS); bf16_t* F = (bf16_t*)(ws + OFF_F); bf16_t* PPb = (bf16_t*)(ws + OFF_PP); bf16_t* X = (bf16_t*)(ws + OFF_X);
+    const XcdBarrier xb = xcd_barrier_post((unsigned*)(ws + OFF_BAR), (volatile LAS unsigned*)(lds + LDS_XB), (unsigned)nwg);
+    const XcdBarrier xg = xcd_barrier_post((unsigned*)(ws + OFF_BAR + 16384 * (1 + grp)), (volatile LAS unsigned*)(lds + LDS_XB) + 2, (unsigned)ng);
+    unsigned* wflag = (unsigned*)(ws + OFF_BAR + 49152);
+    const int row0 = grp * SEQ;
+    bf16_t* HB = (bf16_t*)(ws + OFF_HB); float* RS = (float*)(ws + OFF_RS); bf16_t* F = (bf16_t*)(ws + OFF_F);
+    bf16_t* HBg = HB + (size_t)row0 * DM; float* RSg = RS + row0; bf16_t* Fg = F + (size_t)row0 * DM;
+    bf16_t* Xg = (bf16_t*)(ws + OFF_X + (size_t)grp * XG_BYTES);
     pg8::StaticOrder S;
 
-    if (PH & (1u << 0)) {
     { CvtDesc d{PIN(3), PIN(4), (bf16_t*)(ws + OFF_W1A), DM, DFF, 2 * DFF, 1, PIN(2)}; cvt_run(d, lds, wg, nwg); }
-    { CvtDesc d{PIN(5), nullptr, (bf16_t*)(ws + OFF_W1B), DFF, DM, DM, 0, nullptr}; cvt_run(d, lds, wg, nwg); }
-    { CvtDesc d{PIN(8), nullptr, (bf16_t*)(ws + OFF_WQKV), DM, NQKV, NQKV, 2, PIN(7)}; cvt_run(d, lds, wg, nwg); }
-    { CvtDesc d{PIN(11), nullptr, (bf16_t*)(ws + OFF_WO), DM, DM, DM, 0, nullptr}; cvt_run(d, lds, wg, nwg); }
     { float* rc = (float*)(ws + OFF_ROPE); float* rsn = rc + SEQ * 64;
       for (int i = wg * 512 + fresh_tid(); i < SEQ * 64; i += nwg * 512) { const int pos = i >> 6, k = i & 63;
           const float inv = exp2f(-(float)k * (13.287712379549449f / 64.0f)); const float ang = (float)pos * inv;
           double rev = (double)ang * 0.15915494309189535; rev -= floor(rev); const float fr = (float)rev;
           rc[i] = __builtin_amdgcn_cosf(fr); rsn[i] = __builtin_amdgcn_sinf(fr); } }
     { const f32x4* pp = (const f32x4*)PIN(1); u32x2* po = (u32x2*)(ws + OFF_PBF);
-      for (int i = wg * 512 + fresh_tid(); i < MTOK * PLE / 4; i += nwg * 512) { const f32x4 v = __builtin_nontemporal_load(pp + i); u32x2 w; w.x = cvt_pk_bf16(v[0], v[1]); w.y = cvt_pk_bf16(v[2], v[3]); po[i] = w; } }
-    rowwise_phase<0>(PIN(0), HB, nullptr, nullptr, 0.f, RS, nullptr, wg, nwg);
-    }
+      for (int i = wg * 512 + fresh_tid(); i < MTOK * PLE / 4; i += nwg * 512) { const f32x4 v = pp[i]; u32x2 w; w.x = cvt_pk_bf16(v[0], v[1]); w.y = cvt_pk_bf16(v[2], v[3]); po[i] = w; } }
+    rowwise_phase<0>(PIN(0), HB, nullptr, nullptr, 0.f, RS, nullptr, wg, nwg, 0, MTOK);
     xcd_barrier(xb);
-    for (int rep_ = 0; rep_ < GEMM_REP; ++rep_) if (PH & (1u << 1)) {
-    { pg8::Gemm g{HB, (const bf16_t*)(ws + OFF_W1A), MTOK, 2 * DFF, DM}; S.init(MTOK, 2 * DFF, nwg, wg); pg8::EpiSwiglu E{X, RS}; pg8::gemm_phase(lds, g, S, E); }
-    }
-    xcd_barrier(xb);
-    for (int rep_ = 0; rep_ < GEMM_REP; ++rep_) if (PH & (1u << 2)) {
-    { pg8::Gemm g{X, (const bf16_t*)(ws + OFF_W1B), MTOK, DM, DFF}; S.init(MTOK, DM, nwg, wg); pg8::EpiPlain E{F, DM}; pg8::gemm_phase(lds, g, S, E); }
-    }
-    xcd_barrier(xb);
-    if (PH & (1u << 3)) {
-    rowwise_phase<3>(nullptr, HB, F, PIN(6), 0.5f, RS, nullptr, wg, nwg);
-    { CvtDesc d{PIN(14), PIN(15), (bf16_t*)(ws + OFF_W1A), DM, DFF, 2 * DFF, 1, PIN(13)}; cvt_run(d, lds, wg, nwg); }
-    { CvtDesc d{PIN(16), nullptr, (bf16_t*)(ws + OFF_W1B), DFF, DM, DM, 0, nullptr}; cvt_run(d, lds, wg, nwg); }
-    }
-    xcd_barrier(xb);
-    for (int rep_ = 0; rep_ < GEMM_REP; ++rep_) if (PH & (1u << 4)) {
-    { pg8::Gemm g{HB, (const bf16_t*)(ws + OFF_WQKV), MTOK, NQKV, DM}; S.init(MTOK, NQKV, nwg, wg);
-      pg8::EpiQkv E{X, (const float*)(ws + OFF_ROPE), (const float*)(ws + OFF_ROPE) + SEQ * 64, RS}; pg8::gemm_phase(lds, g, S, E); }
-    }
-    xcd_barrier(xb);
-    for (int rep_ = 0; rep_ < ATT_REP; ++rep_) if (PH & (1u << 5)) {
-    attn_phase(ws, (unsigned char*)POUT, PIN(9), lds, wg, nwg);
-    }
-    xcd_barrier(xb);
-    if (PH & (1u << 6)) {
-    merge_phase(ws, (unsigned char*)POUT, PIN(10), wg, nwg);
-    { CvtDesc d{PIN(19), nullptr, (bf16_t*)(ws + OFF_WPG), DM, DM, DM, 0, PIN(18)}; cvt_run(d, lds, wg, nwg); }
-    { CvtDesc d{PIN(20), nullptr, (bf16_t*)(ws + OFF_WPP), PLE, DM, DM, 0, nullptr}; cvt_run(d, lds, wg, nwg); }
-    }
-    xcd_barrier(xb);
-    for (int rep_ = 0; rep_ < GEMM_REP; ++rep_) if (PH & (1u << 7)) {
-    { pg8::Gemm g{X, (const bf16_t*)(ws + OFF_WO), MTOK, DM, DM}; S.init(MTOK, DM, nwg, wg); pg8::EpiPlain E{F, DM}; pg8::gemm_phase(lds, g, S, E); }
-    }
-    xcd_barrier(xb);
-    if (PH & (1u << 8)) {
-    rowwise_phase<3>(nullptr, HB, F, PIN(12), 1.0f, RS, nullptr, wg, nwg);
-    }
-    xcd_barrier(xb);
-    for (int rep_ = 0; rep_ < GEMM_REP; ++rep_) if (PH & (1u << 9)) {
-    { pg8::Gemm g{(const bf16_t*)(ws + OFF_PBF), (const bf16_t*)(ws + OFF_WPP), MTOK, DM, PLE}; S.init(MTOK, DM, nwg, wg); pg8::EpiPlain E{PPb, DM}; pg8::gemm_phase(lds, g, S, E); }
-    __syncthreads();
-    { pg8::Gemm g{HB, (const bf16_t*)(ws + OFF_W1A), MTOK, 2 * DFF, DM}; S.init(MTOK, 2 * DFF, nwg, wg); pg8::EpiSwiglu E{X, RS}; pg8::gemm_phase(lds, g, S, E); }
-    }
-    xcd_barrier(xb);
-    for (int rep_ = 0; rep_ < GEMM_REP; ++rep_) if (PH & (1u << 10)) {
-    { pg8::Gemm g{X, (const bf16_t*)(ws + OFF_W1B), MTOK, DM, DFF}; S.init(MTOK, DM, nwg, wg); pg8::EpiPlain E{F, DM}; pg8::gemm_phase(lds, g, S, E); }
-    }
-    xcd_barrier(xb);
-    if (PH & (1u << 11)) {
-    rowwise_phase<3>(nullptr, HB, F, PIN(17), 0.5f, RS, nullptr, wg, nwg);
-    }
-    xcd_barrier(xb);
-    for (int rep_ = 0; rep_ < GEMM_REP; ++rep_) if (PH & (1u << 12)) {
-    { pg8::Gemm g{HB, (const bf16_t*)(ws + OFF_WPG), MTOK, DM, DM}; S.init(MTOK, DM, nwg, wg); pg8::EpiPle E{F, PPb, RS}; pg8::gemm_phase(lds, g, S, E); }
-    }
-    xcd_barrier(xb);
-    if (PH & (1u << 13)) {
-    rowwise_phase<2>(nullptr, HB, F, PIN(21), 1.0f, nullptr, POUT, wg, nwg);
-    }
+    if (grp == 1) {
+        { CvtDesc d{PIN(5), nullptr, (bf16_t*)(ws + OFF_W1B), DFF, DM, DM, 0, nullptr}; cvt_run(d, lds, gi, ng); }
+        { CvtDesc d{PIN(8), nullptr, (bf16_t*)(ws + OFF_WQKV), DM, NQKV, NQKV, 2, PIN(7)}; cvt_run(d, lds, gi, ng); }
+        { CvtDesc d{PIN(11), nullptr, (bf16_t*)(ws + OFF_WO), DM, DM, DM, 0, nullptr}; cvt_run(d, lds, gi, ng); }
+        { CvtDesc d{PIN(14), PIN(15), (bf16_t*)(ws + OFF_W2A), DM, DFF, 2 * DFF, 1, PIN(13)}; cvt_run(d, lds, gi, ng); }
+        { CvtDesc d{PIN(16), nullptr, (bf16_t*)(ws + OFF_W2B), DFF, DM, DM, 0, nullptr}; cvt_run(d, lds, gi, ng); }
+        { CvtDesc d{PIN(19), nullptr, (bf16_t*)(ws + OFF_WPG), DM, DM, DM, 0, PIN(18)}; cvt_run(d, lds, gi, ng); }
+        { CvtDesc d{PIN(20), nullptr, (bf16_t*)(ws + OFF_WPP), PLE, DM, DM, 0, nullptr}; cvt_run(d, lds, gi, ng); }
+        xcd_barrier(xg);
+        if (gi == 0 && threadIdx.x == 0) __hip_atomic_store(wflag, 1u, __ATOMIC_RELAXED, __HIP_MEMORY_SCOPE_AGENT);
+    }
+    { pg8::Gemm g{HBg, (const bf16_t*)(ws + OFF_W1A), SEQ, 2 * DFF, DM}; S.init(SEQ, 2 * DFF, ng, gi); pg8::EpiSwiglu E{Xg, RSg}; pg8::gemm_phase(lds, g, S, E); }
+    if (grp == 0) {
+        if (threadIdx.x == 0) { unsigned sp = 0; while (__hip_atomic_load(wflag, __ATOMIC_RELAXED, __HIP_MEMORY_SCOPE_AGENT) == 0u && ++sp < (1u << 24)) __builtin_amdgcn_s_sleep(8); }
+    }
+    xcd_barrier(xg);
+    { pg8::Gemm g{Xg, (const bf16_t*)(ws + OFF_W1B), SEQ, DM, DFF}; S.init(SEQ, DM, ng, gi); pg8::EpiPlain E{Fg, DM}; pg8::gemm_phase(lds, g, S, E); }
+    xcd_barrier(xg);
+    rowwise_phase<3>(nullptr, HB, F, PIN(6), 0.5f, RS, nullptr, gi, ng, row0, row0 + SEQ);
+    xcd_barrier(xg);
+    { pg8::Gemm g{HBg, (const bf16_t*)(ws + OFF_WQKV), SEQ, NQKV, DM}; S.init(SEQ, NQKV, ng, gi);
+      pg8::EpiQkv E{Xg, (const float*)(ws + OFF_ROPE), (const float*)(ws + OFF_ROPE) + SEQ * 64, RSg}; pg8::gemm_phase(lds, g, S, E); }
+    xcd_barrier(xg);
+    attn_phase(ws, (unsigned char*)POUT, PIN(9), lds, gi, ng, grp);
+    xcd_barrier(xg);
+    merge_phase(ws, (unsigned char*)POUT, PIN(10), gi, ng, grp);
+    xcd_barrier(xg);
+    { pg8::Gemm g{Xg, (const bf16_t*)(ws + OFF_WO), SEQ, DM, DM}; S.init(SEQ, DM, ng, gi); pg8::EpiPlain E{Fg, DM}; pg8::gemm_phase(lds, g, S, E); }
+    xcd_barrier(xg);
+    rowwise_phase<3>(nullptr, HB, F, PIN(12), 1.0f, RS, nullptr, gi, ng, row0, row0 + SEQ);
+    xcd_barrier(xg);
+    { pg8::Gemm g{HBg, (const bf16_t*)(ws + OFF_W2A), SEQ, 2 * DFF, DM}; S.init(SEQ, 2 * DFF, ng, gi); pg8::EpiSwiglu E{Xg, RSg}; pg8::gemm_phase(lds, g, S, E); }
+    xcd_barrier(xg);
+    { pg8::Gemm g{Xg, (const bf16_t*)(ws + OFF_W2B), SEQ, DM, DFF}; S.init(SEQ, DM, ng, gi); pg8::EpiPlain E{Fg, DM}; pg8::gemm_phase(lds, g, S, E); }
+    xcd_barrier(xg);
+    rowwise_phase<3>(nullptr, HB, F, PIN(17), 0.5f, RS, nullptr, gi, ng, row0, row0 + SEQ);
+    xcd_barrier(xg);
+    { pg8::Gemm g{(const bf16_t*)(ws + OFF_PBF) + (size_t)row0 * PLE, (const bf16_t*)(ws + OFF_WPP), SEQ, DM, PLE}; S.init(SEQ, DM, ng, gi); pg8::EpiPlain E{Xg, DM}; pg8::gemm_phase(lds, g, S, E); }
+    asm volatile("s_waitcnt vmcnt(0)" ::: "memory"); __syncthreads();
+    { pg8::Gemm g{HBg, (const bf16_t*)(ws + OFF_WPG), SEQ, DM, DM}; S.init(SEQ, DM, ng, gi); pg8::EpiPle E{Fg, Xg, RSg}; pg8::gemm_phase(lds, g, S, E); }
+    xcd_barrier(xg);
+    rowwise_phase<2>(nullptr, HB, F, PIN(21), 1.0f, nullptr, POUT, gi, ng, row0, row0 + SEQ);
 }
 
 extern "C" void kernel_launch(void* const* d_in, const int* in_sizes, int n_in, void* d_out, int out_size, void* d_ws, size_t ws_size, hipStream_t stream) {
@@ -754,7 +743,7 @@
     Params p{};
     for (int i = 0; i < 22; ++i) p.in[i] = (const float*)d_in[i];
     p.out = (float*)d_out; p.ws = (unsigned char*)d_ws;
-    (void)hipMemsetAsync((unsigned char*)d_ws + OFF_BAR, 0, XCD_BAR_WORDS * 4, stream);
+    (void)hipMemsetAsync((unsigned char*)d_ws + OFF_BAR, 0, 65536, stream);
     void* args[] = {&p};
     hipError_t e = hipLaunchCooperativeKernel((const void*)fwd_megakernel, dim3(grid_blocks), dim3(512), args, LDS_BYTES, stream);
     if (e != hipSuccess) fprintf(stderr, "cooperative launch failed: %s (grid %d)\n", hipGetErrorString(e), grid_blocks);
```

Result: faster. 3.024 ms (median of 2 runs) (-3.2%).
